# Kernel tuning notes

Hardware: AMD Instinct MI355X
Metric: run time of the kernel (lower is better)

Reference implementation:

```python
"""Hybrid parallel-head-group backbone for a diffusion / flow-matching generator over latent tokens.

Four trunk layers. In each layer one RMSNorm + adaLN-modulated input feeds a single combined input
projection whose columns are split among four parallel token mixers, each a quarter of the mixing width:
  A  bidirectional chunked gated linear attention (GLA, low-rank data-dependent forget gate), 4 heads
  B  Conformer convolution module (GLU -> depthwise conv width 31 -> LayerNorm -> swish)
  C  short gated convolution (B * conv3(C * h))
  D  multi-head latent attention (low-rank q / kv, decoupled 2-D axial rotary key), 4 heads
Mixer outputs are concatenated and pass through one output projection, followed by an adaLN-gated
residual add and an adaLN-modulated SwiGLU FFN. Context tokens are an un-noised prefix using the same
weights, modulated by c_ctx, and read only context; latent tokens read context and latent.

Inputs:  x (BATCH, SEQ, D_MODEL), c (BATCH, D_MODEL), ctx (BATCH, CTX_LEN, D_MODEL), c_ctx (D_MODEL,),
         per-layer parameters stacked on a leading DEPTH axis.
Output:  latent stream (BATCH, SEQ, D_MODEL) after the final RMSNorm.
"""
import jax, jax.numpy as jnp
from jax import lax
import numpy as np

D_MODEL = 2048
BATCH = 2
SEQ = 4096
DEPTH = 4

GRID_W = 64
CTX_LEN = 256
EPS = 1e-6

D_MIX = D_MODEL
GLA_HEADS = 4
GLA_DK = 128
GLA_DV = 128
GLA_W = GLA_HEADS * GLA_DV
GLA_GATE_RANK = 16
GLA_GATE_NORM = 16.0
GLA_CHUNK = 64
CONF_W = 512
CONF_KERNEL = 31
SC_W = 512
SC_KERNEL = 3
MLA_HEADS = 4
MLA_NOPE = 128
MLA_ROPE = 64
MLA_V = 128
MLA_Q_RANK = 384
MLA_KV_RANK = 128
Q_BLOCK = 128
AXIS_DIM = MLA_ROPE // 2
ROPE_FREQS = AXIS_DIM // 2
ROPE_BASE = 10000.0
D_FF = -(-8 * D_MODEL // (3 * 256)) * 256

IN_SIZES = (GLA_HEADS * GLA_DK, GLA_HEADS * GLA_DK, GLA_W, GLA_W, GLA_GATE_RANK, GLA_GATE_RANK,
            CONF_W, CONF_W,
            SC_W, SC_W, SC_W,
            MLA_Q_RANK, MLA_KV_RANK, MLA_ROPE)
IN_W = sum(IN_SIZES)
IN_SPLITS = tuple(int(s) for s in np.cumsum(IN_SIZES)[:-1])


def rms_norm(x, g):
    xf = x.astype(jnp.float32)
    y = xf * lax.rsqrt(jnp.mean(xf * xf, axis=-1, keepdims=True) + EPS)
    return (y * g.astype(jnp.float32)).astype(x.dtype)


def layer_norm(x, g, b):
    xf = x.astype(jnp.float32)
    mu = jnp.mean(xf, axis=-1, keepdims=True)
    xc = xf - mu
    y = xc * lax.rsqrt(jnp.mean(xc * xc, axis=-1, keepdims=True) + EPS)
    return (y * g.astype(jnp.float32) + b.astype(jnp.float32)).astype(x.dtype)


def depthwise_conv(u, w):
    return lax.conv_general_dilated(u, w[:, None, :].astype(u.dtype), window_strides=(1,), padding='SAME',
                                    dimension_numbers=('NWC', 'WIO', 'NWC'),
                                    feature_group_count=u.shape[-1])


def to_heads(t, d):
    return jnp.swapaxes(t.reshape(t.shape[0], t.shape[1], -1, d), 1, 2)


def rope_tables(L):
    rows = L // GRID_W
    row = jnp.repeat(jnp.arange(rows, dtype=jnp.float32), GRID_W)
    col = jnp.tile(jnp.arange(GRID_W, dtype=jnp.float32), rows)
    inv = ROPE_BASE ** (-jnp.arange(ROPE_FREQS, dtype=jnp.float32) * 2.0 / AXIS_DIM)
    ang = jnp.stack([row[:, None] * inv, col[:, None] * inv], axis=1)
    return jnp.cos(ang), jnp.sin(ang)


def apply_rope(t, cos, sin):
    tr = t.reshape(t.shape[:-1] + (2, 2, ROPE_FREQS)).astype(jnp.float32)
    t1, t2 = tr[..., 0, :], tr[..., 1, :]
    out = jnp.stack([t1 * cos - t2 * sin, t2 * cos + t1 * sin], axis=-2)
    return out.reshape(t.shape).astype(t.dtype)


def gla_chunked(q, k, v, logd, s0):
    """Chunked gated linear attention. q,k,logd (B,H,L,DK); v (B,H,L,DV); s0 (B,H,DK,DV).
    S_t = diag(exp(logd_t)) S_{t-1} + k_t^T v_t ; o_t = q_t S_t. Returns (o, S_final)."""
    q, k, v, logd = (t.astype(jnp.float32) for t in (q, k, v, logd))
    b_, h_, L, _ = q.shape
    n = L // GLA_CHUNK

    def chunks(t):
        return jnp.moveaxis(t.reshape(b_, h_, n, GLA_CHUNK, t.shape[-1]), 2, 0)

    idx = jnp.arange(GLA_CHUNK)
    lower = (idx[:, None] >= idx[None, :])[..., None]

    def step(s, inp):
        qi, ki, vi, gi = inp
        bcum = jnp.cumsum(gi, axis=2)
        o_inter = jnp.einsum('bhcd,bhde->bhce', qi * jnp.exp(bcum), s)
        diff = bcum[:, :, :, None, :] - bcum[:, :, None, :, :]
        decay = jnp.where(lower, jnp.exp(jnp.minimum(diff, 0.0)), 0.0)
        scores = jnp.einsum('bhid,bhjd,bhijd->bhij', qi, ki, decay)
        o_intra = jnp.einsum('bhij,bhje->bhie', scores, vi)
        blast = bcum[:, :, -1:, :]
        s_new = jnp.exp(blast[:, :, 0, :])[..., None] * s + jnp.einsum(
            'bhcd,bhce->bhde', ki * jnp.exp(blast - bcum), vi)
        return s_new, o_inter + o_intra

    s_fin, oc = lax.scan(step, s0.astype(jnp.float32), (chunks(q), chunks(k), chunks(v), chunks(logd)))
    return jnp.moveaxis(oc, 0, 2).reshape(b_, h_, L, -1), s_fin


def gla_mixer(zc, zl, fg_up, fg_b, onorm_g, need_ctx):
    def prep(z):
        q, k, v, g, lr_f, lr_b = z
        q = to_heads(q, GLA_DK) * (GLA_DK ** -0.5)
        lds = [to_heads(jax.nn.log_sigmoid((lr @ fg_up[d] + fg_b[d]).astype(jnp.float32)) / GLA_GATE_NORM,
                        GLA_DK) for d, lr in enumerate((lr_f, lr_b))]
        return q, to_heads(k, GLA_DK), to_heads(v, GLA_DV), g, lds

    qc, kc, vc, gc, ldc = prep(zc)
    ql, kl, vl, gl, ldl = prep(zl)
    flip = lambda t: jnp.flip(t, axis=2)
    zero = jnp.zeros(qc.shape[:2] + (GLA_DK, GLA_DV), jnp.float32)
    oc_f, s_cf = gla_chunked(qc, kc, vc, ldc[0], zero)
    ol_f, _ = gla_chunked(ql, kl, vl, ldl[0], s_cf)
    oc_b, s_cb = gla_chunked(flip(qc), flip(kc), flip(vc), flip(ldc[1]), zero)
    ol_b, _ = gla_chunked(flip(ql), flip(kl), flip(vl), flip(ldl[1]), s_cb)

    def finish(o, g):
        o = rms_norm(o, onorm_g)
        o = jnp.swapaxes(o, 1, 2).reshape(g.shape[0], g.shape[1], GLA_W)
        return (o * jax.nn.silu(g.astype(jnp.float32))).astype(g.dtype)

    out_l = finish(ol_f + flip(ol_b), gl)
    out_c = finish(oc_f + flip(oc_b), gc) if need_ctx else None
    return out_c, out_l


def conformer_conv(a, gate, dw, dw_b, ln_g, ln_b):
    u = a * jax.nn.sigmoid(gate)
    u = depthwise_conv(u, dw) + dw_b
    return jax.nn.silu(layer_norm(u, ln_g, ln_b))


def short_conv(bg, cg, h, dw):
    return bg * depthwise_conv(cg * h, dw)


def block_attention(qn, qr, kn, kr, v):
    """qn (B,Lq,H,NOPE), qr (B,Lq,H,ROPE), kn (B,Lk,H,NOPE), kr (B,Lk,ROPE) shared over heads,
    v (B,Lk,H,V). Dense softmax swept over 128-query blocks. Returns (B,Lq,H*V)."""
    b_, lq, h_, _ = qn.shape
    nb = lq // Q_BLOCK
    scale = (MLA_NOPE + MLA_ROPE) ** -0.5

    def blk(args):
        qn_b, qr_b = args
        s = jnp.einsum('bqhd,bkhd->bhqk', qn_b, kn) + jnp.einsum('bqhr,bkr->bhqk', qr_b, kr)
        p = jax.nn.softmax(s.astype(jnp.float32) * scale, axis=-1).astype(v.dtype)
        return jnp.einsum('bhqk,bkhd->bqhd', p, v)

    split = lambda t: jnp.moveaxis(t.reshape(b_, nb, Q_BLOCK, h_, t.shape[-1]), 1, 0)
    out = lax.map(blk, (split(qn), split(qr)))
    return jnp.moveaxis(out, 0, 1).reshape(b_, lq, h_ * MLA_V)


def mla_mixer(zc, zl, q_norm_g, kv_norm_g, w_uq, w_ukv, cos, sin, need_ctx):
    def project(z):
        cq, ckv, kr = z
        b_, n = cq.shape[:2]
        q = (rms_norm(cq, q_norm_g) @ w_uq).reshape(b_, n, MLA_HEADS, MLA_NOPE + MLA_ROPE)
        kv = (rms_norm(ckv, kv_norm_g) @ w_ukv).reshape(b_, n, MLA_HEADS, MLA_NOPE + MLA_V)
        return q[..., :MLA_NOPE], q[..., MLA_NOPE:], kv[..., :MLA_NOPE], kr, kv[..., MLA_NOPE:]

    qn_c, qr_c, kn_c, kr_c, v_c = project(zc)
    qn_l, qr_l, kn_l, kr_l, v_l = project(zl)
    qr_l = apply_rope(qr_l, cos[:, None], sin[:, None])
    kr_l = apply_rope(kr_l, cos, sin)
    out_l = block_attention(qn_l, qr_l, jnp.concatenate([kn_c, kn_l], axis=1),
                            jnp.concatenate([kr_c, kr_l], axis=1), jnp.concatenate([v_c, v_l], axis=1))
    out_c = block_attention(qn_c, qr_c, kn_c, kr_c, v_c) if need_ctx else None
    return out_c, out_l


def swiglu(h, w1, w3, w2):
    return (jax.nn.silu(h @ w1) * (h @ w3)) @ w2


def trunk_layer(x, ctx, mod_l, mod_c, p, cos, sin, need_ctx):
    sh1, sc1, g1, sh2, sc2, g2 = jnp.split(mod_l[:, None, :], 6, axis=-1)
    csh1, csc1, cg1, csh2, csc2, cg2 = jnp.split(mod_c, 6, axis=-1)
    n_ctx = ctx.shape[1]
    hl = rms_norm(x, p['norm1_g']) * (1 + sc1) + sh1
    hc = rms_norm(ctx, p['norm1_g']) * (1 + csc1) + csh1
    z = jnp.concatenate([hc, hl], axis=1) @ p['w_in']
    zc = jnp.split(z[:, :n_ctx], IN_SPLITS, axis=-1)
    zl = jnp.split(z[:, n_ctx:], IN_SPLITS, axis=-1)

    gla_c, gla_l = gla_mixer(zc[0:6], zl[0:6], p['gla_fg_up'], p['gla_fg_b'], p['gla_onorm_g'], need_ctx)
    conf = lambda zz: conformer_conv(zz[6], zz[7], p['conf_dw'], p['conf_dw_b'], p['conf_ln_g'], p['conf_ln_b'])
    sconv = lambda zz: short_conv(zz[8], zz[9], zz[10], p['sc_dw'])
    mla_c, mla_l = mla_mixer(zc[11:14], zl[11:14], p['mla_q_norm_g'], p['mla_kv_norm_g'],
                             p['mla_w_uq'], p['mla_w_ukv'], cos, sin, need_ctx)

    o_l = jnp.concatenate([gla_l, conf(zl), sconv(zl), mla_l], axis=-1) @ p['w_out']
    x = x + g1 * o_l
    x = x + g2 * swiglu(rms_norm(x, p['norm2_g']) * (1 + sc2) + sh2, p['ffn_w1'], p['ffn_w3'], p['ffn_w2'])
    if need_ctx:
        o_c = jnp.concatenate([gla_c, conf(zc), sconv(zc), mla_c], axis=-1) @ p['w_out']
        ctx = ctx + cg1 * o_c
        ctx = ctx + cg2 * swiglu(rms_norm(ctx, p['norm2_g']) * (1 + csc2) + csh2,
                                 p['ffn_w1'], p['ffn_w3'], p['ffn_w2'])
    return x, ctx


def setup_inputs(seed: int = 0) -> dict:
    key = jax.random.key(seed)
    ks = iter(jax.random.split(key, 32))
    D = D_MODEL
    nrm = lambda shape, scale: jax.random.normal(next(ks), shape, jnp.float32) * scale
    gain = lambda shape: 1.0 + nrm(shape, 0.05)
    return {
        "x": nrm((BATCH, SEQ, D), 1.0),
        "c": nrm((BATCH, D), 1.0),
        "ctx": nrm((BATCH, CTX_LEN, D), 1.0),
        "c_ctx": nrm((D,), 1.0),
        "norm1_g": gain((DEPTH, D)),
        "w_mod": nrm((DEPTH, D, 6 * D), 0.5 * D ** -0.5),
        "b_mod": nrm((DEPTH, 6 * D), 0.02),
        "w_in": nrm((DEPTH, D, IN_W), D ** -0.5),
        "gla_fg_up": nrm((DEPTH, 2, GLA_GATE_RANK, GLA_HEADS * GLA_DK), GLA_GATE_RANK ** -0.5),
        "gla_fg_b": nrm((DEPTH, 2, GLA_HEADS * GLA_DK), 0.1),
        "gla_onorm_g": gain((DEPTH, GLA_DV)),
        "conf_dw": nrm((DEPTH, CONF_KERNEL, CONF_W), CONF_KERNEL ** -0.5),
        "conf_dw_b": nrm((DEPTH, CONF_W), 0.02),
        "conf_ln_g": gain((DEPTH, CONF_W)),
        "conf_ln_b": nrm((DEPTH, CONF_W), 0.02),
        "sc_dw": nrm((DEPTH, SC_KERNEL, SC_W), SC_KERNEL ** -0.5),
        "mla_q_norm_g": gain((DEPTH, MLA_Q_RANK)),
        "mla_kv_norm_g": gain((DEPTH, MLA_KV_RANK)),
        "mla_w_uq": nrm((DEPTH, MLA_Q_RANK, MLA_HEADS * (MLA_NOPE + MLA_ROPE)), MLA_Q_RANK ** -0.5),
        "mla_w_ukv": nrm((DEPTH, MLA_KV_RANK, MLA_HEADS * (MLA_NOPE + MLA_V)), MLA_KV_RANK ** -0.5),
        "w_out": nrm((DEPTH, D_MIX, D), D_MIX ** -0.5),
        "norm2_g": gain((DEPTH, D)),
        "ffn_w1": nrm((DEPTH, D, D_FF), D ** -0.5),
        "ffn_w3": nrm((DEPTH, D, D_FF), D ** -0.5),
        "ffn_w2": nrm((DEPTH, D_FF, D), D_FF ** -0.5),
        "final_norm_g": gain((D,)),
    }


def reference(x, c, ctx, c_ctx, norm1_g, w_mod, b_mod, w_in, gla_fg_up, gla_fg_b, gla_onorm_g,
              conf_dw, conf_dw_b, conf_ln_g, conf_ln_b, sc_dw, mla_q_norm_g, mla_kv_norm_g,
              mla_w_uq, mla_w_ukv, w_out, norm2_g, ffn_w1, ffn_w3, ffn_w2, final_norm_g):
    cos, sin = rope_tables(x.shape[1])
    c_act = jax.nn.silu(c)
    cc_act = jax.nn.silu(c_ctx)
    for i in range(DEPTH):
        mod_l = c_act @ w_mod[i] + b_mod[i]
        mod_c = cc_act @ w_mod[i] + b_mod[i]
        p = dict(norm1_g=norm1_g[i], w_in=w_in[i], gla_fg_up=gla_fg_up[i], gla_fg_b=gla_fg_b[i],
                 gla_onorm_g=gla_onorm_g[i], conf_dw=conf_dw[i], conf_dw_b=conf_dw_b[i],
                 conf_ln_g=conf_ln_g[i], conf_ln_b=conf_ln_b[i], sc_dw=sc_dw[i],
                 mla_q_norm_g=mla_q_norm_g[i], mla_kv_norm_g=mla_kv_norm_g[i], mla_w_uq=mla_w_uq[i],
                 mla_w_ukv=mla_w_ukv[i], w_out=w_out[i], norm2_g=norm2_g[i], ffn_w1=ffn_w1[i],
                 ffn_w3=ffn_w3[i], ffn_w2=ffn_w2[i])
        x, ctx = trunk_layer(x, ctx, mod_l, mod_c, p, cos, sin, need_ctx=(i < DEPTH - 1))
    return rms_norm(x, final_norm_g)
```

## Files before the change

kernel.hip:

```cpp
#include <hip/hip_runtime.h>
#include <cstdio>
#include <cstdint>

#ifndef MK_MULTI
#define MK_MULTI 0
#endif

#ifndef PH_MASK
#define PH_MASK 0xFFFFFFFFu
#endif
#define PHM(b) ((PH_MASK >> (b)) & 1u)
#ifndef PROBE_ID
#define PROBE_ID 0
#endif
#define PREP(id) (PROBE_ID == (id) ? 2 : 1)
#define LAS __attribute__((address_space(3)))
#define GAS __attribute__((address_space(1)))
typedef unsigned short bf16_t;
typedef short bf16x8 __attribute__((ext_vector_type(8)));
typedef short s16x4 __attribute__((ext_vector_type(4)));
typedef float f32x4 __attribute__((ext_vector_type(4)));
typedef float f32x2 __attribute__((ext_vector_type(2)));
typedef float f32x16 __attribute__((ext_vector_type(16)));
typedef unsigned u32x4 __attribute__((ext_vector_type(4)));
typedef unsigned u32x2 __attribute__((ext_vector_type(2)));

constexpr int DM = 2048, NB = 2, SEQ = 4096, CTX = 256, DEPTH = 4, DFF = 5632;
constexpr int ML = NB * SEQ, MC = NB * CTX, MT = ML + MC;
constexpr int INW = 5216, INWP = 5376;
constexpr int ZQ = 0, ZK = 512, ZV = 1024, ZG = 1536, ZLR = 2048, ZCA = 2080, ZCG = 2592, ZSB = 3104, ZSC = 3616, ZSH = 4128, ZCQ = 4640, ZCKV = 5024, ZKR = 5152;
constexpr int NUP = 1792, KUP = 512;
constexpr int NCH = 68;
constexpr float EPS = 1e-6f;

constexpr size_t al256(size_t x) { return (x + 255) / 256 * 256; }
constexpr size_t WS_CTL = 0, CTL_BYTES = 1u << 20;
constexpr size_t WS_ROPE = WS_CTL + CTL_BYTES;
constexpr size_t WS_MODP = WS_ROPE + 8192;
constexpr size_t WS_MODV = WS_MODP + al256((size_t)8 * 4 * 3 * 12288 * 4);
constexpr size_t WS_RSTAT = WS_MODV + al256((size_t)4 * 3 * 6 * 2048 * 4);
constexpr size_t WS_WIN = WS_RSTAT + al256((size_t)4 * MT * 2 * 4);
constexpr size_t WS_WOUT = WS_WIN + (size_t)4 * INWP * DM * 2;
constexpr size_t WS_W13 = WS_WOUT + (size_t)4 * DM * DM * 2;
constexpr size_t WS_W2 = WS_W13 + (size_t)4 * 2 * DFF * DM * 2;
constexpr size_t WS_WUP = WS_W2 + (size_t)4 * DM * DFF * 2;
constexpr size_t WS_XRES = WS_WUP + (size_t)4 * NUP * KUP * 2;
constexpr size_t WS_H = WS_XRES + (size_t)MT * DM * 4;
constexpr size_t WS_Z = WS_H + (size_t)MT * DM * 2;
constexpr size_t WS_QKV = WS_Z + (size_t)MT * INWP * 2;
constexpr size_t WS_MIX = WS_QKV + (size_t)MT * NUP * 2;
constexpr size_t WS_U = WS_MIX + (size_t)MT * DM * 2;
constexpr size_t WS_GU = WS_U + (size_t)MT * DFF * 2;
constexpr size_t WS_GD = WS_GU + (size_t)16 * NCH * 16384 * 4;
constexpr size_t WS_GS = WS_GD + (size_t)16 * NCH * 128 * 4;
constexpr size_t WS_OP = WS_GS + (size_t)16 * NCH * 16384 * 2;
constexpr size_t WS_LSE = WS_OP + (size_t)2 * ML * 512 * 4;
constexpr size_t WS_END = WS_LSE + (size_t)2 * ML * 4 * 4;

constexpr int LDS_MAIN = 131072, LDS_MISC = LDS_MAIN, LDS_BYTES = LDS_MAIN + 1024;

__device__ __forceinline__ unsigned cvt_pk_bf16(float lo, float hi) { unsigned r; asm volatile("v_cvt_pk_bf16_f32 %0, %1, %2" : "=v"(r) : "v"(lo), "v"(hi)); return r; }
__device__ __forceinline__ float bf2f(unsigned short b) { return __uint_as_float(((unsigned)b) << 16); }
__device__ __forceinline__ float bflo(unsigned w) { return __uint_as_float(w << 16); }
__device__ __forceinline__ float bfhi(unsigned w) { return __uint_as_float(w & 0xffff0000u); }
__device__ __forceinline__ unsigned short f2bf(float f) { return (unsigned short)(cvt_pk_bf16(f, 0.f) & 0xffffu); }
__device__ __forceinline__ float wave_sum(float v) {
#pragma unroll
    for (int o = 1; o < 64; o <<= 1) v += __shfl_xor(v, o);
    return v;
}
__device__ __forceinline__ float sigmoidf_(float x) { return 1.0f / (1.0f + __expf(-x)); }
__device__ __forceinline__ float siluf_(float x) { return x / (1.0f + __expf(-x)); }
__device__ __forceinline__ float dot4(const f32x4& v) { return (v[0] * v[0] + v[1] * v[1]) + (v[2] * v[2] + v[3] * v[3]); }
#define LDS_WAIT() asm volatile("s_waitcnt lgkmcnt(0)" ::: "memory")
#define VM_WAIT() asm volatile("s_waitcnt vmcnt(0)" ::: "memory")

namespace pg8 {
#define PG8_LAS __attribute__((address_space(3)))
constexpr int BM = 256, BK = 64, HALF = 128, HTB = HALF * BK * 2, STAGE_BYTES = 8 * HTB, NXCD = 8, WGM = 8;
__host__ __device__ __forceinline__ int lds_byte(int r, int c) { const int st = (r >> 4) * 2 + (c >> 5), rr = r & 15, cc = c & 31, ob = rr * 64 + cc * 2; return st * 1024 + (ob ^ (((ob >> 9) & 1) << 5)); }
__host__ __device__ __forceinline__ void stage_rc(int b, int& R, int& C) { const int st = b / 1024, sb = b % 1024, swz = sb ^ (((sb >> 9) & 1) << 5); R = (st >> 1) * 16 + swz / 64; C = (st & 1) * 32 + (swz % 64) / 2; }
__host__ __device__ __forceinline__ int perm32(int rho) { const int n = rho >> 4, i = rho & 15; return 8 * (i >> 2) + 4 * n + (i & 3); }
struct Unit { int pm, pn; };
struct Gemm { const bf16_t* A; const bf16_t* Bt; int M, N, K, lda, ldb; };
struct StaticOrder {
    int nM, nN, nwg, G, c;
    __host__ __device__ void init(int M, int N, int G_, int c_) { nM = M / BM; nN = N / BM; nwg = nM * nN; G = G_; c = c_; }
    __host__ __device__ bool next(int i, Unit& u) const {
        const long L = (long)i * G + c; if (L >= nwg) return false;
        int wgid = (int)L; { const int q = nwg / NXCD, r = nwg % NXCD, xcd = wgid % NXCD, off = wgid / NXCD; wgid = (xcd < r ? xcd * (q + 1) : r * (q + 1) + (xcd - r) * q) + off; }
        const int nig = WGM * nN, gid = wgid / nig, fm = gid * WGM, gsz = (nM - fm) < WGM ? (nM - fm) : WGM;
        u.pm = fm + ((wgid % nig) % gsz); u.pn = (wgid % nig) / gsz; return true;
    }
    __device__ __forceinline__ void a_ready(const Unit&) const {}
    __device__ __forceinline__ void done(const Unit&) const {}
};
template <class Epi, class Sched, bool ALIGN_EPI = true, bool SP2 = true>
__device__ __forceinline__ void gemm_phase(PG8_LAS unsigned char* lds, const Gemm g, const Sched& S, const Epi& E, const int tid) {
    const int wid = __builtin_amdgcn_readfirstlane(tid >> 6), lane = tid & 63, wr = wid >> 2, wc = wid & 3, fr = lane & 15, fq = lane >> 4;
    const int K = g.K, nt = K / BK;
    unsigned voffA[2], voffB[2];
#pragma unroll
    for (int i = 0; i < 2; ++i) { int R, C; stage_rc(tid * 16 + i * 8192, R, C); const int Rb = Epi::PERM ? ((R & ~31) + perm32(R & 31)) : R;
        voffA[i] = (unsigned)(R * g.lda + C) * 2u; voffB[i] = (unsigned)(Rb * g.ldb + C) * 2u; }
    const size_t kstep = (size_t)(BK * 2);
    const size_t hstepA = (size_t)HALF * g.lda * 2, hstepB = (size_t)HALF * g.ldb * 2;
    const size_t tstepA = 2 * hstepA, tstepB = 2 * hstepB;
    const unsigned ldsw = (unsigned)wid * 1024u;
    const int aoff = lds_byte(wr * 64 + fr, fq * 8), boff = lds_byte(wc * 32 + fr, fq * 8);
#define PG8_SA(b, h) (((b) * 2 + (h)) * HTB)
#define PG8_SB(b, h) ((4 + (b) * 2 + (h)) * HTB)
#define PG8_STAGE(bufoff, gbase, voff) do { _Pragma("unroll") for (int _i = 0; _i < 2; ++_i) \
        __builtin_amdgcn_global_load_lds((const unsigned*)((const char*)(gbase) + (voff)[_i]), (PG8_LAS unsigned*)(lds + (bufoff) + ldsw + _i * 8192), 16, 0, 0); } while (0)
#define PG8_LDA(dst, b, h) do { _Pragma("unroll") for (int m = 0; m < 4; ++m) _Pragma("unroll") for (int k = 0; k < 2; ++k) dst[m][k] = *(const PG8_LAS bf16x8*)(lds + PG8_SA(b, h) + aoff + m * 2048 + k * 1024); } while (0)
#define PG8_LDB(dst, b, h) do { _Pragma("unroll") for (int n = 0; n < 2; ++n) _Pragma("unroll") for (int k = 0; k < 2; ++k) dst[n][k] = *(const PG8_LAS bf16x8*)(lds + PG8_SB(b, h) + boff + n * 2048 + k * 1024); } while (0)
#define PG8_MMA(ai, bj, At, Bt) do { __builtin_amdgcn_s_setprio(1); _Pragma("unroll") for (int m = 0; m < 4; ++m) _Pragma("unroll") for (int n = 0; n < 2; ++n) _Pragma("unroll") for (int k = 0; k < 2; ++k) \
        acc[ai][bj][m][n] = __builtin_amdgcn_mfma_f32_16x16x32_bf16(Bt[n][k], At[m][k], acc[ai][bj][m][n], 0, 0, 0); __builtin_amdgcn_s_setprio(0); } while (0)
#define PG8_WAIT_V(n) asm volatile("s_waitcnt vmcnt(" #n ")" ::: "memory")
#define PG8_WAIT_L(n) asm volatile("s_waitcnt lgkmcnt(" #n ")" ::: "memory")
#define PG8_BAR __builtin_amdgcn_s_barrier()
#define PG8_SCHED __builtin_amdgcn_sched_barrier(0)
    Unit cur, nxt; int ui = 0;
    if (!S.next(0, cur)) return;
    f32x4 acc[2][2][4][2];
#pragma unroll
    for (int a = 0; a < 2; ++a)
#pragma unroll
        for (int b = 0; b < 2; ++b)
#pragma unroll
            for (int m = 0; m < 4; ++m)
#pragma unroll
                for (int n = 0; n < 2; ++n) acc[a][b][m][n] = (f32x4){0.f, 0.f, 0.f, 0.f};
    bf16x8 At[4][2], B0[2][2], B1[2][2];
    const char* cA = (const char*)g.A + (size_t)cur.pm * tstepA; const char* cB = (const char*)g.Bt + (size_t)cur.pn * tstepB;
    S.a_ready(cur);
    if constexpr (SP2) {
        PG8_STAGE(PG8_SB(0, 0), cB, voffB); PG8_STAGE(PG8_SB(0, 1), cB + hstepB, voffB); PG8_STAGE(PG8_SA(0, 0), cA, voffA); PG8_STAGE(PG8_SA(0, 1), cA + hstepA, voffA);
        if (wr == 1) PG8_BAR;
        PG8_WAIT_V(2); PG8_BAR;
        PG8_STAGE(PG8_SB(1, 0), cB + kstep, voffB); PG8_STAGE(PG8_SA(1, 0), cA + kstep, voffA); PG8_STAGE(PG8_SB(1, 1), cB + hstepB + kstep, voffB);
        PG8_WAIT_V(6); PG8_BAR;
    } else {
        PG8_STAGE(PG8_SB(0, 0), cB, voffB); PG8_STAGE(PG8_SA(0, 0), cA, voffA); PG8_STAGE(PG8_SB(0, 1), cB + hstepB, voffB); PG8_STAGE(PG8_SA(0, 1), cA + hstepA, voffA);
        if (wr == 1) PG8_BAR;
        PG8_WAIT_V(4); PG8_BAR;
        PG8_STAGE(PG8_SB(1, 0), cB + kstep, voffB); PG8_STAGE(PG8_SA(1, 0), cA + kstep, voffA); PG8_STAGE(PG8_SB(1, 1), cB + hstepB + kstep, voffB);
        PG8_WAIT_V(6); PG8_BAR;
    }
    for (;;) {
        const bool has_next = S.next(ui + 1, nxt);
        const char* nA = has_next ? (const char*)g.A + (size_t)nxt.pm * tstepA : cA; const char* nB = has_next ? (const char*)g.Bt + (size_t)nxt.pn * tstepB : cB;
        for (int t = 0; t < nt; t += 2) {
            const bool last = (t == nt - 2);
            const char* a1 = cA + (size_t)(t + 1) * kstep;
            const char* a2 = last ? nA : cA + (size_t)(t + 2) * kstep; const char* b2 = last ? nB : cB + (size_t)(t + 2) * kstep;
            const char* a3 = a2 + kstep; const char* b3 = b2 + kstep;
            if (last && has_next) S.a_ready(nxt);
            if constexpr (SP2) {
            PG8_LDB(B0, 0, 0); PG8_LDB(B1, 0, 1); PG8_SCHED; PG8_LDA(At, 0, 0); PG8_STAGE(PG8_SA(1, 1), a1 + hstepA, voffA);
            PG8_WAIT_V(8); PG8_WAIT_L(0); PG8_BAR; PG8_MMA(0, 0, At, B0); PG8_MMA(0, 1, At, B1); PG8_BAR; PG8_SCHED;
            PG8_LDA(At, 0, 1); PG8_STAGE(PG8_SB(0, 0), b2, voffB); PG8_STAGE(PG8_SB(0, 1), b2 + hstepB, voffB); PG8_STAGE(PG8_SA(0, 0), a2, voffA);
            PG8_WAIT_V(8); PG8_WAIT_L(0); PG8_BAR; PG8_MMA(1, 0, At, B0); PG8_MMA(1, 1, At, B1); PG8_BAR; PG8_SCHED;
            PG8_LDB(B0, 1, 0); PG8_LDB(B1, 1, 1); PG8_SCHED; PG8_LDA(At, 1, 0); PG8_STAGE(PG8_SA(0, 1), a2 + hstepA, voffA);
            PG8_WAIT_V(8); PG8_WAIT_L(0); PG8_BAR; PG8_MMA(0, 0, At, B0); PG8_MMA(0, 1, At, B1); PG8_BAR; PG8_SCHED;
            PG8_LDA(At, 1, 1); PG8_STAGE(PG8_SB(1, 0), b3, voffB); PG8_STAGE(PG8_SB(1, 1), b3 + hstepB, voffB); PG8_STAGE(PG8_SA(1, 0), a3, voffA);
            PG8_WAIT_V(8); PG8_WAIT_L(0); PG8_BAR; PG8_MMA(1, 0, At, B0); PG8_MMA(1, 1, At, B1); PG8_BAR; PG8_SCHED;
            } else {
            PG8_LDB(B0, 0, 0); PG8_SCHED; PG8_LDA(At, 0, 0); PG8_STAGE(PG8_SA(1, 1), a1 + hstepA, voffA);
            PG8_WAIT_L(8); PG8_BAR; PG8_WAIT_L(0); PG8_MMA(0, 0, At, B0); PG8_BAR; PG8_SCHED;
            PG8_LDB(B1, 0, 1); PG8_STAGE(PG8_SB(0, 0), b2, voffB);
            PG8_BAR; PG8_WAIT_L(0); PG8_MMA(0, 1, At, B1); PG8_BAR;
            PG8_LDA(At, 0, 1); PG8_STAGE(PG8_SA(0, 0), a2, voffA);
            PG8_BAR; PG8_WAIT_L(0); PG8_MMA(1, 0, At, B0); PG8_BAR; PG8_SCHED;
            PG8_STAGE(PG8_SB(0, 1), b2 + hstepB, voffB);
            PG8_WAIT_V(6); PG8_BAR; PG8_MMA(1, 1, At, B1); PG8_BAR;
            PG8_LDB(B0, 1, 0); PG8_SCHED; PG8_LDA(At, 1, 0); PG8_STAGE(PG8_SA(0, 1), a2 + hstepA, voffA);
            PG8_WAIT_L(8); PG8_BAR; PG8_WAIT_L(0); PG8_MMA(0, 0, At, B0); PG8_BAR; PG8_SCHED;
            PG8_LDB(B1, 1, 1); PG8_STAGE(PG8_SB(1, 0), b3, voffB);
            PG8_BAR; PG8_WAIT_L(0); PG8_MMA(0, 1, At, B1); PG8_BAR;
            PG8_LDA(At, 1, 1); PG8_STAGE(PG8_SA(1, 0), a3, voffA);
            PG8_BAR; PG8_WAIT_L(0); PG8_MMA(1, 0, At, B0); PG8_BAR; PG8_SCHED;
            PG8_STAGE(PG8_SB(1, 1), b3 + hstepB, voffB);
            PG8_WAIT_V(6); PG8_BAR; PG8_MMA(1, 1, At, B1); PG8_BAR;
            }
        }
        if constexpr (ALIGN_EPI) { if (wr == 0) PG8_BAR; }
        E(acc, cur, wr, wc, fr, fq);
        if (!has_next) break;
#pragma unroll
        for (int a = 0; a < 2; ++a)
#pragma unroll
            for (int b = 0; b < 2; ++b)
#pragma unroll
                for (int m = 0; m < 4; ++m)
#pragma unroll
                    for (int n = 0; n < 2; ++n) acc[a][b][m][n] = (f32x4){0.f, 0.f, 0.f, 0.f};
        cur = nxt; cA = nA; cB = nB; ++ui;
        if constexpr (ALIGN_EPI) { if (wr == 1) PG8_BAR; }
    }
    PG8_WAIT_V(0);
    if constexpr (!ALIGN_EPI) { if (wr == 0) PG8_BAR; }
    PG8_BAR;
#undef PG8_SA
#undef PG8_SB
#undef PG8_STAGE
#undef PG8_LDA
#undef PG8_LDB
#undef PG8_MMA
#undef PG8_WAIT_V
#undef PG8_WAIT_L
#undef PG8_BAR
#undef PG8_SCHED
}

__device__ __forceinline__ void rope8(f32x4& v0, f32x4& v1, const f32x2* cs) {
    const f32x2 c0 = cs[0], c1 = cs[1], c2 = cs[2], c3 = cs[3];
    float a, b;
    a = v0[0]; b = v0[1]; v0[0] = a * c0.x - b * c0.y; v0[1] = b * c0.x + a * c0.y;
    a = v0[2]; b = v0[3]; v0[2] = a * c1.x - b * c1.y; v0[3] = b * c1.x + a * c1.y;
    a = v1[0]; b = v1[1]; v1[0] = a * c2.x - b * c2.y; v1[1] = b * c2.x + a * c2.y;
    a = v1[2]; b = v1[3]; v1[2] = a * c3.x - b * c3.y; v1[3] = b * c3.x + a * c3.y;
}

struct EpiIn {
    static constexpr bool PERM = true;
    bf16_t* Z; float* rstat; const f32x2* rope;
    __device__ __forceinline__ void operator()(const f32x4 (&acc)[2][2][4][2], const Unit& u, int wr, int wc, int fr, int fq) const {
        const int row0 = u.pm * BM + wr * 64 + fr; const int colw0 = u.pn * BM + wc * 32;
        const bool special = (u.pn >= 18);
#pragma unroll
        for (int ai = 0; ai < 2; ++ai)
#pragma unroll
            for (int m = 0; m < 4; ++m) {
                const int row = row0 + ai * HALF + m * 16;
                bf16_t* rowp = Z + (size_t)row * INWP + colw0 + 8 * fq;
                float sq = 0.f, skv = 0.f;
#pragma unroll
                for (int bj = 0; bj < 2; ++bj) {
                    f32x4 v0 = acc[ai][bj][m][0], v1 = acc[ai][bj][m][1];
                    if (special) {
                        const int colw = colw0 + bj * HALF;
                        if (colw >= ZCQ && colw < ZCKV) sq += dot4(v0) + dot4(v1);
                        else if (colw >= ZCKV && colw < ZKR) skv += dot4(v0) + dot4(v1);
                        else if (colw >= ZKR && colw < INW && u.pm < 32) {
                            const int axis = (colw - ZKR) >> 5, t = row & (SEQ - 1), pos = axis ? (t & 63) : (t >> 6);
                            rope8(v0, v1, rope + pos * 16 + 4 * fq);
                        }
                    }
                    u32x4 w; w.x = cvt_pk_bf16(v0[0], v0[1]); w.y = cvt_pk_bf16(v0[2], v0[3]); w.z = cvt_pk_bf16(v1[0], v1[1]); w.w = cvt_pk_bf16(v1[2], v1[3]);
                    *(u32x4*)(rowp + bj * HALF) = w;
                }
                if (special) {
                    sq += __shfl_xor(sq, 16); sq += __shfl_xor(sq, 32); skv += __shfl_xor(skv, 16); skv += __shfl_xor(skv, 32);
                    if (fq == 0) { if (sq != 0.f) atomicAdd(rstat + (size_t)row * 2, sq); if (skv != 0.f) atomicAdd(rstat + (size_t)row * 2 + 1, skv); }
                }
            }
    }
};
struct EpiUp {
    static constexpr bool PERM = true;
    bf16_t* O; const float* rstat; const f32x2* rope;
    __device__ __forceinline__ void operator()(const f32x4 (&acc)[2][2][4][2], const Unit& u, int wr, int wc, int fr, int fq) const {
        const int row0 = u.pm * BM + wr * 64 + fr; const int colw0 = u.pn * BM + wc * 32;
#pragma unroll
        for (int ai = 0; ai < 2; ++ai)
#pragma unroll
            for (int m = 0; m < 4; ++m) {
                const int row = row0 + ai * HALF + m * 16;
                const f32x2 ss = *(const f32x2*)(rstat + (size_t)row * 2);
                const float rq = rsqrtf(ss.x * (1.0f / 384.0f) + EPS), rkv = rsqrtf(ss.y * (1.0f / 128.0f) + EPS);
                bf16_t* rowp = O + (size_t)row * NUP + colw0 + 8 * fq;
#pragma unroll
                for (int bj = 0; bj < 2; ++bj) {
                    const int colw = colw0 + bj * HALF;
                    const float sc = colw < 768 ? rq : rkv;
                    f32x4 v0 = acc[ai][bj][m][0] * sc, v1 = acc[ai][bj][m][1] * sc;
                    if (colw < 768 && u.pm < 32) {
                        const int within = colw % 192;
                        if (within >= 128) { const int axis = (within - 128) >> 5, t = row & (SEQ - 1), pos = axis ? (t & 63) : (t >> 6); rope8(v0, v1, rope + pos * 16 + 4 * fq); }
                    }
                    u32x4 w; w.x = cvt_pk_bf16(v0[0], v0[1]); w.y = cvt_pk_bf16(v0[2], v0[3]); w.z = cvt_pk_bf16(v1[0], v1[1]); w.w = cvt_pk_bf16(v1[2], v1[3]);
                    *(u32x4*)(rowp + bj * HALF) = w;
                }
            }
    }
};
struct EpiRes {
    static constexpr bool PERM = false;
    const float* base_lat; const float* base_ctx; float* out; const float* gate;
    __device__ __forceinline__ void operator()(const f32x4 (&acc)[2][2][4][2], const Unit& u, int wr, int wc, int fr, int fq) const {
        const int row0 = u.pm * BM + wr * 64 + fr, col0 = u.pn * BM + wc * 32 + 4 * fq;
        const int r = u.pm < 16 ? 0 : (u.pm < 32 ? 1 : 2);
        const float* gp = gate + (size_t)r * 6 * DM + col0;
        f32x4 gv[2][2];
#pragma unroll
        for (int bj = 0; bj < 2; ++bj)
#pragma unroll
            for (int n = 0; n < 2; ++n) gv[bj][n] = *(const f32x4*)(gp + bj * HALF + n * 16);
#pragma unroll
        for (int ai = 0; ai < 2; ++ai)
#pragma unroll
            for (int m = 0; m < 4; ++m) {
                const int row = row0 + ai * HALF + m * 16;
                const float* bp = (u.pm < 32 ? base_lat + (size_t)row * DM : base_ctx + (size_t)(row - ML) * DM) + col0;
                float* op = out + (size_t)row * DM + col0;
#pragma unroll
                for (int bj = 0; bj < 2; ++bj)
#pragma unroll
                    for (int n = 0; n < 2; ++n) { const f32x4 b = *(const f32x4*)(bp + bj * HALF + n * 16); *(f32x4*)(op + bj * HALF + n * 16) = b + gv[bj][n] * acc[ai][bj][m][n]; }
            }
    }
};
struct EpiSwiglu {
    static constexpr bool PERM = true;
    bf16_t* U;
    __device__ __forceinline__ void operator()(const f32x4 (&acc)[2][2][4][2], const Unit& u, int wr, int wc, int fr, int fq) const {
        const int row0 = u.pm * BM + wr * 64 + fr, oc = u.pn * HALF + wc * 32 + 8 * fq;
#pragma unroll
        for (int ai = 0; ai < 2; ++ai)
#pragma unroll
            for (int m = 0; m < 4; ++m) {
                const int row = row0 + ai * HALF + m * 16;
                float o[8];
#pragma unroll
                for (int n = 0; n < 2; ++n)
#pragma unroll
                    for (int j = 0; j < 4; ++j) { const float a = acc[ai][0][m][n][j], b = acc[ai][1][m][n][j]; o[n * 4 + j] = a * b * __builtin_amdgcn_rcpf(1.0f + __builtin_amdgcn_exp2f(-1.4426950408889634f * a)); }
                u32x4 w; w.x = cvt_pk_bf16(o[0], o[1]); w.y = cvt_pk_bf16(o[2], o[3]); w.z = cvt_pk_bf16(o[4], o[5]); w.w = cvt_pk_bf16(o[6], o[7]);
                *(u32x4*)(U + (size_t)row * DFF + oc) = w;
            }
    }
};
}

#define XB_TMO      128
#define XB_XCNT(j)  (256  + 64 * (j))
#define XB_XSUB(j)  (1280 + 64 * (j))
#define XB_XGEN(j)  (2304 + 64 * (j))
#define XB_TOP      3328
#define XB_TOPGEN   3392
#define XCD_BAR_WORDS 3456
#define XB_SPIN_CAP (1u << 18)
__device__ __forceinline__ unsigned xb_ld(unsigned* p)              { return __hip_atomic_load(p, __ATOMIC_RELAXED, __HIP_MEMORY_SCOPE_AGENT); }
__device__ __forceinline__ unsigned xb_add(unsigned* p, unsigned v) { return __hip_atomic_fetch_add(p, v, __ATOMIC_RELAXED, __HIP_MEMORY_SCOPE_AGENT); }
__device__ __forceinline__ unsigned xb_xcc_id() { return (unsigned)__builtin_amdgcn_s_getreg((3 << 11) | 20) & 0xFu; }
#define XB_SPIN(cond, bar) do { unsigned _sp = 0; while (cond) { __builtin_amdgcn_s_sleep(1); \
    if ((++_sp & 255u) == 0u) { if (xb_ld(&(bar)[XB_TMO])) break; if (_sp > XB_SPIN_CAP) { atomicAdd(&(bar)[XB_TMO], 1u); break; } } } } while (0)
struct XcdBarrier { unsigned* bar; unsigned x; volatile LAS unsigned* st; };
__device__ __forceinline__ XcdBarrier xcd_barrier_post(unsigned* bar, volatile LAS unsigned* st) {
    XcdBarrier b; b.bar = bar; b.x = xb_xcc_id(); b.st = st;
    if (threadIdx.x == 0) (void)xb_add(&bar[XB_XCNT(b.x)], 1u);
    return b;
}
__device__ __forceinline__ void xcd_barrier_complete(unsigned* bar, unsigned x, unsigned& nloc, unsigned& nx) {
    const unsigned G = gridDim.x * gridDim.y * gridDim.z;
    unsigned sum, cnt, mine, sp = 0u;
    for (;;) {
        sum = 0u; cnt = 0u; mine = 0u;
#pragma unroll
        for (unsigned j = 0; j < 16; ++j) { const unsigned c = xb_ld(&bar[XB_XCNT(j)]); sum += c; cnt += (c > 0u) ? 1u : 0u; mine = (j == x) ? c : mine; }
        if (sum == G) break;
        __builtin_amdgcn_s_sleep(1);
        if ((++sp & 255u) == 0u) { if (xb_ld(&bar[XB_TMO])) break; if (sp > XB_SPIN_CAP) { atomicAdd(&bar[XB_TMO], 1u); break; } }
    }
    nloc = mine > 0u ? mine : 1u; nx = cnt > 0u ? cnt : 1u;
}
__device__ __forceinline__ void xcd_barrier(const XcdBarrier& b) {
    asm volatile("s_waitcnt vmcnt(0)" ::: "memory");
    __syncthreads();
    if (threadIdx.x == 0) {
        unsigned* bar = b.bar;
        __builtin_amdgcn_s_waitcnt(0);
        unsigned nloc = b.st[0], nx = b.st[1];
        if (nloc == 0u) { xcd_barrier_complete(bar, b.x, nloc, nx); b.st[0] = nloc; b.st[1] = nx; }
        const unsigned old = xb_add(&bar[XB_XSUB(b.x)], 1u);
        const unsigned gen = old / nloc;
        if (old + 1u == (gen + 1u) * nloc) {
            __builtin_amdgcn_fence(__ATOMIC_RELEASE, "agent");
            asm volatile("s_waitcnt vmcnt(0)" ::: "memory");
            const unsigned og = xb_add(&bar[XB_TOP], 1u);
            const unsigned tg = og / nx;
            if (og + 1u == (tg + 1u) * nx) xb_add(&bar[XB_TOPGEN], 1u);
            else XB_SPIN(xb_ld(&bar[XB_TOPGEN]) == tg, bar);
            __builtin_amdgcn_fence(__ATOMIC_ACQUIRE, "agent");
            xb_add(&bar[XB_XGEN(b.x)], 1u);
            asm volatile("s_waitcnt vmcnt(0)" ::: "memory");
        } else {
            XB_SPIN(xb_ld(&bar[XB_XGEN(b.x)]) == gen, bar);
            __builtin_amdgcn_fence(__ATOMIC_ACQUIRE, "agent");
            asm volatile("s_waitcnt vmcnt(0)" ::: "memory");
        }
    }
    __syncthreads();
}

struct Params {
    const float *x, *c, *ctx, *c_ctx, *norm1_g, *w_mod, *b_mod, *w_in, *fg_up, *fg_b, *onorm_g, *conf_dw, *conf_dw_b, *conf_ln_g, *conf_ln_b, *sc_dw,
                *qn_g, *kvn_g, *w_uq, *w_ukv, *w_out, *norm2_g, *w1, *w3, *w2, *final_g;
    float* out; unsigned char* ws; int ph_lo, ph_hi;
};

template <class RowMap>
__device__ __forceinline__ void transpose_item64(const float* W, int N, bf16_t* WT, int ldk, int kofs, const RowMap& rm, const float* gain, LAS unsigned* scr, int item, int lane) {
    const int nblk = (N + 63) >> 6, kb = item / nblk, nb = item % nblk, k0 = 64 * kb, n0 = 64 * nb;
    const bool nvalid = (n0 + lane) < N;
    const float* src = W + (size_t)k0 * N + n0 + (nvalid ? lane : 0);
    float v[64];
#pragma unroll
    for (int kk = 0; kk < 64; ++kk) v[kk] = src[(size_t)kk * N];
    if (gain) {
#pragma unroll
        for (int kk = 0; kk < 64; ++kk) v[kk] *= gain[k0 + kk];
    }
#pragma unroll
    for (int j = 0; j < 32; ++j) scr[lane * 33 + j] = cvt_pk_bf16(v[2 * j], v[2 * j + 1]);
    LDS_WAIT(); asm volatile("" ::: "memory");
    const int c = lane & 7;
#pragma unroll
    for (int j = 0; j < 8; ++j) { const int n = (lane >> 3) + 8 * j;
        if (n0 + n < N) { const LAS unsigned* q = scr + n * 33 + 4 * c; u32x4 o; o.x = q[0]; o.y = q[1]; o.z = q[2]; o.w = q[3];
            *(u32x4*)(WT + (size_t)rm(n0 + n) * ldk + kofs + k0 + 8 * c) = o; } }
    LDS_WAIT(); asm volatile("" ::: "memory");
}
struct RmId { __device__ __forceinline__ int operator()(int n) const { return n; } };
struct RmIn { __device__ __forceinline__ int operator()(int n) const { if (n < ZKR) return n; const int rc = n - ZKR, a = rc >> 5, hf = (rc >> 4) & 1, i = rc & 15; return ZKR + a * 32 + 2 * i + hf; } };
struct RmUq { __device__ __forceinline__ int operator()(int n) const { const int hd = n / 192, within = n % 192; if (within < 128) return n; const int rc = within - 128, a = rc >> 5, hf = (rc >> 4) & 1, i = rc & 15; return hd * 192 + 128 + a * 32 + 2 * i + hf; } };
struct RmOff { int off; __device__ __forceinline__ int operator()(int n) const { return off + n; } };
struct RmFf { int off; __device__ __forceinline__ int operator()(int n) const { return (n >> 7) * 256 + off + (n & 127); } };

struct Frame {
    LAS unsigned char* lds; int tid, lane, wave, G, bid; unsigned char* ws; const Params* p;
};

__device__ __forceinline__ void phase_p0a(const Params& P, LAS unsigned char* lds, int tid, int lane, int wave, int G, int bid) {
    unsigned char* ws = P.ws;
    const int gw = bid * 8 + wave, NGW = G * 8;
    const int gt = bid * 512 + tid, NGT = G * 512;
    LAS float* act = (LAS float*)(lds + 8 * 8448);
    for (int i = tid; i < 3 * DM; i += 512) { const int r = i / DM, k = i % DM; const float v = r < 2 ? P.c[r * DM + k] : P.c_ctx[k]; act[i] = v / (1.0f + expf(-v)); }
    __syncthreads();
    {
        float* modp = (float*)(ws + WS_MODP);
        for (int it = gw; it < 4 * 48 * 8; it += NGW) {
            const int layer = it / 384, rem = it % 384, cb = rem / 8, ks = rem % 8;
            const int col0 = cb * 256 + lane * 4;
            const float* Wp = P.w_mod + ((size_t)layer * DM + (size_t)ks * 256) * 12288 + col0;
            const LAS float* a0 = act + ks * 256;
            f32x4 s0 = {0.f, 0.f, 0.f, 0.f}, s1 = s0, s2 = s0;
#pragma unroll 16
            for (int k = 0; k < 256; ++k) { const f32x4 w = *(const f32x4*)(Wp + (size_t)k * 12288); s0 += w * a0[k]; s1 += w * a0[DM + k]; s2 += w * a0[2 * DM + k]; }
            float* o = modp + (((size_t)ks * 4 + layer) * 3) * 12288 + col0;
            *(f32x4*)(o) = s0; *(f32x4*)(o + 12288) = s1; *(f32x4*)(o + 2 * 12288) = s2;
        }
    }
    {
        LAS unsigned* scr = (LAS unsigned*)(lds + wave * 8448);
        constexpr int I_IN = (DM / 64) * ((INW + 63) / 64), I_OUT = (DM / 64) * (DM / 64), I_FF = (DM / 64) * (DFF / 64), I_W2 = (DFF / 64) * (DM / 64), I_UQ = (384 / 64) * (768 / 64), I_UKV = (128 / 64) * (1024 / 64);
        constexpr int PER_LAYER = I_IN + I_OUT + 2 * I_FF + I_W2 + I_UQ + I_UKV;
        for (int it = gw; it < 4 * PER_LAYER; it += NGW) {
            const int layer = it / PER_LAYER; int r = it % PER_LAYER;
            if (r < I_IN) { transpose_item64(P.w_in + (size_t)layer * DM * INW, INW, (bf16_t*)(ws + WS_WIN) + (size_t)layer * INWP * DM, DM, 0, RmIn{}, nullptr, scr, r, lane); continue; } r -= I_IN;
            if (r < I_OUT) { transpose_item64(P.w_out + (size_t)layer * DM * DM, DM, (bf16_t*)(ws + WS_WOUT) + (size_t)layer * DM * DM, DM, 0, RmId{}, nullptr, scr, r, lane); continue; } r -= I_OUT;
            if (r < I_FF) { transpose_item64(P.w1 + (size_t)layer * DM * DFF, DFF, (bf16_t*)(ws + WS_W13) + (size_t)layer * 2 * DFF * DM, DM, 0, RmFf{0}, nullptr, scr, r, lane); continue; } r -= I_FF;
            if (r < I_FF) { transpose_item64(P.w3 + (size_t)layer * DM * DFF, DFF, (bf16_t*)(ws + WS_W13) + (size_t)layer * 2 * DFF * DM, DM, 0, RmFf{128}, nullptr, scr, r, lane); continue; } r -= I_FF;
            if (r < I_W2) { transpose_item64(P.w2 + (size_t)layer * DFF * DM, DM, (bf16_t*)(ws + WS_W2) + (size_t)layer * DM * DFF, DFF, 0, RmId{}, nullptr, scr, r, lane); continue; } r -= I_W2;
            if (r < I_UQ) { transpose_item64(P.w_uq + (size_t)layer * 384 * 768, 768, (bf16_t*)(ws + WS_WUP) + (size_t)layer * NUP * KUP, KUP, 0, RmUq{}, P.qn_g + layer * 384, scr, r, lane); continue; } r -= I_UQ;
            transpose_item64(P.w_ukv + (size_t)layer * 128 * 1024, 1024, (bf16_t*)(ws + WS_WUP) + (size_t)layer * NUP * KUP, KUP, 384, RmOff{768}, P.kvn_g + layer * 128, scr, r, lane);
        }
    }
    {
        constexpr int PADW = (INWP - INW) * DM / 8;
        for (int i = gt; i < 4 * PADW; i += NGT) { const int layer = i / PADW, j = i % PADW;
            *(u32x4*)((bf16_t*)(ws + WS_WIN) + ((size_t)layer * INWP + INW) * DM + (size_t)j * 8) = (u32x4){0u, 0u, 0u, 0u}; }
        constexpr int ZQ_ = 768 * 16, ZKV_ = 1024 * 48;
        for (int i = gt; i < 4 * (ZQ_ + ZKV_); i += NGT) { const int layer = i / (ZQ_ + ZKV_), j = i % (ZQ_ + ZKV_);
            bf16_t* WU = (bf16_t*)(ws + WS_WUP) + (size_t)layer * NUP * KUP;
            if (j < ZQ_) *(u32x4*)(WU + (size_t)(j >> 4) * KUP + 384 + (j & 15) * 8) = (u32x4){0u, 0u, 0u, 0u};
            else { const int jj = j - ZQ_; *(u32x4*)(WU + (size_t)(768 + jj / 48) * KUP + (jj % 48) * 8) = (u32x4){0u, 0u, 0u, 0u}; } }
    }
    {
        f32x2* rope = (f32x2*)(ws + WS_ROPE);
        for (int i = gt; i < 1024; i += NGT) { const int pos = i >> 4, f = i & 15; const float inv = powf(10000.0f, -(float)f * 2.0f / 32.0f); const float ang = (float)pos * inv; rope[i] = (f32x2){cosf(ang), sinf(ang)}; }
        float* rs = (float*)(ws + WS_RSTAT);
        for (int i = gt; i < 4 * MT * 2; i += NGT) rs[i] = 0.f;
    }
}
__device__ __forceinline__ void phase_p0b(const Params& P, int tid, int G, int bid) {
    const float* modp = (const float*)(P.ws + WS_MODP); float* modv = (float*)(P.ws + WS_MODV);
    for (int i = bid * 512 + tid; i < 4 * 3 * 12288; i += G * 512) {
        const int layer = i / (3 * 12288), rem = i % (3 * 12288), r = rem / 12288, c12 = rem % 12288, j = c12 / DM, col = c12 % DM;
        float s = P.b_mod[layer * 12288 + c12];
#pragma unroll
        for (int ks = 0; ks < 8; ++ks) s += modp[(((size_t)ks * 4 + layer) * 3 + r) * 12288 + c12];
        if (j == 1) s = P.norm1_g[layer * DM + col] * (1.0f + s);
        if (j == 4) s = P.norm2_g[layer * DM + col] * (1.0f + s);
        modv[(((size_t)layer * 3 + r) * 6 + j) * DM + col] = s;
    }
}

__device__ __forceinline__ void phase_norm(const float* xlat, const float* xctx, const float* modl  , int jg, int jsh, bf16_t* H, int nrows, int lane, int wave, int G, int bid) {
    const int rpw = (nrows + G - 1) / G;
    int cur = -1; f32x4 gsv[8], shv[8];
    for (int k = wave; k < rpw; k += 8) {
        const int row = bid * rpw + k; if (row >= nrows) break;
        const int r = row < SEQ ? 0 : (row < ML ? 1 : 2);
        if (r != cur) { cur = r; const float* gp = modl + ((size_t)r * 6 + jg) * DM; const float* sp = modl + ((size_t)r * 6 + jsh) * DM;
#pragma unroll
            for (int j = 0; j < 8; ++j) { gsv[j] = *(const f32x4*)(gp + (lane + 64 * j) * 4); shv[j] = *(const f32x4*)(sp + (lane + 64 * j) * 4); } }
        const float* xr = row < ML ? xlat + (size_t)row * DM : xctx + (size_t)(row - ML) * DM;
        f32x4 v[8]; float ss = 0.f;
#pragma unroll
        for (int j = 0; j < 8; ++j) { v[j] = *(const f32x4*)(xr + (lane + 64 * j) * 4); ss += dot4(v[j]); }
        const float rstd = rsqrtf(wave_sum(ss) * (1.0f / DM) + EPS);
        bf16_t* hr = H + (size_t)row * DM;
#pragma unroll
        for (int j = 0; j < 8; ++j) { const f32x4 o = v[j] * rstd * gsv[j] + shv[j]; u32x2 w; w.x = cvt_pk_bf16(o[0], o[1]); w.y = cvt_pk_bf16(o[2], o[3]); *(u32x2*)(hr + (lane + 64 * j) * 4) = w; }
    }
}
__device__ __forceinline__ void phase_final(const float* X, const float* g, float* out, int lane, int wave, int G, int bid) {
    for (int row = bid * 8 + wave; row < ML; row += G * 8) {
        const float* xr = X + (size_t)row * DM; f32x4 v[8]; float ss = 0.f;
#pragma unroll
        for (int j = 0; j < 8; ++j) { v[j] = *(const f32x4*)(xr + (lane + 64 * j) * 4); ss += dot4(v[j]); }
        const float rstd = rsqrtf(wave_sum(ss) * (1.0f / DM) + EPS);
#pragma unroll
        for (int j = 0; j < 8; ++j) { const f32x4 gg = *(const f32x4*)(g + (lane + 64 * j) * 4); *(f32x4*)(out + (size_t)row * DM + (lane + 64 * j) * 4) = v[j] * rstd * gg; }
    }
}

constexpr int GL_L = 0;
constexpr int GL_QT = 33792;
constexpr int GL_KT = 51200;
constexpr int GL_PP = 68608;
constexpr int GL_VT = 77824;
constexpr int GL_FG = 96256;
constexpr int GL_LR = 104960;
__device__ __forceinline__ int gla_row0(int b, int id) { return id < 4 ? ML + b * CTX + id * 64 : b * SEQ + (id - 4) * 64; }
__device__ __forceinline__ void gla_load_vT(LAS unsigned char* lds, const bf16_t* Z, int row0, int h, int tid) {
    const int t = tid >> 3, eg = (tid & 7) * 16;
    const u32x4* src = (const u32x4*)(Z + (size_t)(row0 + t) * INWP + ZV + h * 128 + eg);
    const u32x4 a = src[0], b = src[1];
    LAS bf16_t* VT = (LAS bf16_t*)(lds + GL_VT);
    const unsigned w[8] = {a.x, a.y, a.z, a.w, b.x, b.y, b.z, b.w};
#pragma unroll
    for (int i = 0; i < 8; ++i) { VT[(eg + 2 * i) * 72 + t] = (bf16_t)(w[i] & 0xffffu); VT[(eg + 2 * i + 1) * 72 + t] = (bf16_t)(w[i] >> 16); }
}
__device__ __forceinline__ void gla_decay(LAS unsigned char* lds, const bf16_t* Z, const float* fgup  , const float* fgb  , int row0, int h, int dir, int tid) {
    LAS float* FG = (LAS float*)(lds + GL_FG); LAS float* FB = FG + 2048; LAS float* LR = (LAS float*)(lds + GL_LR); LAS float* L = (LAS float*)(lds + GL_L);
    { const int r = tid >> 5, d4 = (tid & 31) * 4; *(LAS f32x4*)(FG + r * 128 + d4) = *(const f32x4*)(fgup + r * 512 + h * 128 + d4); }
    if (tid < 32) *(LAS f32x4*)(FB + tid * 4) = *(const f32x4*)(fgb + h * 128 + tid * 4);
    if (tid < 128) { const int t = tid >> 1, hf = tid & 1; const u32x4 w = *(const u32x4*)(Z + (size_t)(row0 + t) * INWP + ZLR + dir * 16 + hf * 8);
        LAS float* o = LR + t * 16 + hf * 8; o[0] = bflo(w.x); o[1] = bfhi(w.x); o[2] = bflo(w.y); o[3] = bfhi(w.y); o[4] = bflo(w.z); o[5] = bfhi(w.z); o[6] = bflo(w.w); o[7] = bfhi(w.w); }
    __syncthreads();
    {
        const int t = tid >> 3, dg = (tid & 7) * 16;
        f32x4 a[4];
#pragma unroll
        for (int q = 0; q < 4; ++q) a[q] = *(const LAS f32x4*)(FB + dg + 4 * q);
#pragma unroll
        for (int r = 0; r < 16; ++r) { const float lr = LR[t * 16 + r];
#pragma unroll
            for (int q = 0; q < 4; ++q) a[q] += *(const LAS f32x4*)(FG + r * 128 + dg + 4 * q) * lr; }
#pragma unroll
        for (int q = 0; q < 4; ++q) { f32x4 o;
#pragma unroll
            for (int j = 0; j < 4; ++j) { const float x = a[q][j]; o[j] = (fminf(x, 0.f) - log1pf(expf(-fabsf(x)))) * (1.0f / 16.0f); }
            *(LAS f32x4*)(L + t * 132 + dg + 4 * q) = o; }
    }
    __syncthreads();
    if (tid < 128) { float run = 0.f;
        if (dir == 0) { for (int t = 0; t < 64; ++t) { run += L[t * 132 + tid]; L[t * 132 + tid] = run; } }
        else { for (int t = 63; t >= 0; --t) { run += L[t * 132 + tid]; L[t * 132 + tid] = run; } } }
    __syncthreads();
}
__device__ __forceinline__ void gla_g1_item(LAS unsigned char* lds, const Params& P, int layer, int item, int tid, int lane, int wave) {
    const bf16_t* Z = (const bf16_t*)(P.ws + WS_Z);
    const int id = item % NCH, dir = (item / NCH) & 1, h = (item / (2 * NCH)) & 3, b = item / (8 * NCH);
    const int seq = (b * 4 + h) * 2 + dir, row0 = gla_row0(b, id);
    gla_load_vT(lds, Z, row0, h, tid);
    gla_decay(lds, Z, P.fg_up + ((size_t)layer * 2 + dir) * 16 * 512, P.fg_b + ((size_t)layer * 2 + dir) * 512, row0, h, dir, tid);
    LAS float* L = (LAS float*)(lds + GL_L); LAS bf16_t* KH = (LAS bf16_t*)(lds + GL_QT);
    const int tl = dir == 0 ? 63 : 0;
    {
        const int t = tid >> 3, dg = (tid & 7) * 16;
        const u32x4* src = (const u32x4*)(Z + (size_t)(row0 + t) * INWP + ZK + h * 128 + dg);
        const u32x4 a = src[0], bq = src[1]; const unsigned w[8] = {a.x, a.y, a.z, a.w, bq.x, bq.y, bq.z, bq.w};
#pragma unroll
        for (int i = 0; i < 8; ++i) { const int d = dg + 2 * i;
            const float e0 = __expf(L[tl * 132 + d] - L[t * 132 + d]), e1 = __expf(L[tl * 132 + d + 1] - L[t * 132 + d + 1]);
            KH[d * 72 + t] = f2bf(bflo(w[i]) * e0); KH[(d + 1) * 72 + t] = f2bf(bfhi(w[i]) * e1); }
        if (tid < 128) ((float*)(P.ws + WS_GD))[((size_t)seq * NCH + id) * 128 + tid] = __expf(L[tl * 132 + tid]);
    }
    __syncthreads();
    {
        const LAS bf16_t* VT = (const LAS bf16_t*)(lds + GL_VT);
        const int eb = wave >> 1, r32 = lane & 31, hi = lane >> 5;
        float* U = (float*)(P.ws + WS_GU) + ((size_t)seq * NCH + id) * 16384;
#pragma unroll
        for (int q = 0; q < 2; ++q) { const int db = 2 * (wave & 1) + q; f32x16 acc = {};
#pragma unroll
            for (int kk = 0; kk < 4; ++kk) { const bf16x8 av = *(const LAS bf16x8*)(VT + (32 * eb + r32) * 72 + 16 * kk + 8 * hi), bv = *(const LAS bf16x8*)(KH + (32 * db + r32) * 72 + 16 * kk + 8 * hi);
                acc = __builtin_amdgcn_mfma_f32_32x32x16_bf16(av, bv, acc, 0, 0, 0); }
#pragma unroll
            for (int r = 0; r < 16; ++r) { const int e = 32 * eb + (r & 3) + 8 * (r >> 2) + 4 * hi; U[e * 128 + 32 * db + r32] = acc[r]; } }
    }
    __syncthreads();
}
__device__ __forceinline__ void gla_g2(const Params& P, int tid, int G, int bid) {
    const float* U = (const float*)(P.ws + WS_GU); const float* Dv = (const float*)(P.ws + WS_GD); bf16_t* S = (bf16_t*)(P.ws + WS_GS);
    for (int slot = bid * 512 + tid; slot < 16 * 8192; slot += G * 512) {
        const int seq = slot >> 13, el = (slot & 8191) * 2, d = el & 127, dir = seq & 1;
        float s0 = 0.f, s1 = 0.f;
#pragma unroll 4
        for (int p = 0; p < NCH; ++p) {
            const int id = dir == 0 ? p : (p < 4 ? 3 - p : 71 - p);
            const size_t base = ((size_t)seq * NCH + id);
            *(unsigned*)(S + base * 16384 + el) = cvt_pk_bf16(s0, s1);
            const f32x2 u = *(const f32x2*)(U + base * 16384 + el), dd = *(const f32x2*)(Dv + base * 128 + d);
            s0 = dd.x * s0 + u.x; s1 = dd.y * s1 + u.y;
        }
    }
}
__device__ __forceinline__ void gla_g3_item(LAS unsigned char* lds, const Params& P, int layer, int item, int tid, int lane, int wave) {
    const bf16_t* Z = (const bf16_t*)(P.ws + WS_Z);
    const int id = item % NCH, h = (item / NCH) & 3, b = item / (4 * NCH);
    const int row0 = gla_row0(b, id);
    gla_load_vT(lds, Z, row0, h, tid);
    LAS float* L = (LAS float*)(lds + GL_L); LAS bf16_t* QT = (LAS bf16_t*)(lds + GL_QT); LAS bf16_t* KT = (LAS bf16_t*)(lds + GL_KT); LAS bf16_t* PP = (LAS bf16_t*)(lds + GL_PP);
    const LAS bf16_t* VT = (const LAS bf16_t*)(lds + GL_VT);
    const int r32 = lane & 31, hi = lane >> 5, rb = wave >> 2, cb = wave & 3;
    f32x16 o = {};
    for (int dir = 0; dir < 2; ++dir) {
        const int seq = (b * 4 + h) * 2 + dir;
        const bf16_t* Sg = (const bf16_t*)(P.ws + WS_GS) + ((size_t)seq * NCH + id) * 16384 + (size_t)(32 * cb + r32) * 128 + 8 * hi;
        bf16x8 sf[8];
#pragma unroll
        for (int kk = 0; kk < 8; ++kk) sf[kk] = *(const bf16x8*)(Sg + 16 * kk);
        gla_decay(lds, Z, P.fg_up + ((size_t)layer * 2 + dir) * 16 * 512, P.fg_b + ((size_t)layer * 2 + dir) * 512, row0, h, dir, tid);
        {
            const int t = tid >> 3, dg = (tid & 7) * 16;
            const u32x4* qs = (const u32x4*)(Z + (size_t)(row0 + t) * INWP + ZQ + h * 128 + dg); const u32x4* ks = (const u32x4*)(Z + (size_t)(row0 + t) * INWP + ZK + h * 128 + dg);
            const u32x4 qa = qs[0], qb = qs[1], ka = ks[0], kb = ks[1];
            const unsigned qw[8] = {qa.x, qa.y, qa.z, qa.w, qb.x, qb.y, qb.z, qb.w}, kw[8] = {ka.x, ka.y, ka.z, ka.w, kb.x, kb.y, kb.z, kb.w};
            unsigned qo[8], ko[8];
#pragma unroll
            for (int i = 0; i < 8; ++i) { const float b0 = L[t * 132 + dg + 2 * i], b1 = L[t * 132 + dg + 2 * i + 1];
                const float eq0 = __expf(b0) * 0.08838834764831845f, eq1 = __expf(b1) * 0.08838834764831845f, ek0 = __expf(fminf(-b0, 80.f)), ek1 = __expf(fminf(-b1, 80.f));
                qo[i] = cvt_pk_bf16(bflo(qw[i]) * eq0, bfhi(qw[i]) * eq1); ko[i] = cvt_pk_bf16(bflo(kw[i]) * ek0, bfhi(kw[i]) * ek1); }
            *(LAS u32x4*)(QT + t * 136 + dg) = (u32x4){qo[0], qo[1], qo[2], qo[3]}; *(LAS u32x4*)(QT + t * 136 + dg + 8) = (u32x4){qo[4], qo[5], qo[6], qo[7]};
            *(LAS u32x4*)(KT + t * 136 + dg) = (u32x4){ko[0], ko[1], ko[2], ko[3]}; *(LAS u32x4*)(KT + t * 136 + dg + 8) = (u32x4){ko[4], ko[5], ko[6], ko[7]};
        }
        __syncthreads();
        {
            const int bi = wave >> 1, fr = lane & 15, fq = lane >> 4;
#pragma unroll
            for (int q = 0; q < 2; ++q) { const int bj = 2 * (wave & 1) + q; f32x4 acc = {0.f, 0.f, 0.f, 0.f};
#pragma unroll
                for (int kk = 0; kk < 4; ++kk) { const bf16x8 av = *(const LAS bf16x8*)(QT + (16 * bi + fr) * 136 + 32 * kk + 8 * fq), bv = *(const LAS bf16x8*)(KT + (16 * bj + fr) * 136 + 32 * kk + 8 * fq);
                    acc = __builtin_amdgcn_mfma_f32_16x16x32_bf16(av, bv, acc, 0, 0, 0); }
                const int jt = 16 * bj + fr;
#pragma unroll
                for (int r = 0; r < 4; ++r) { const int it = 16 * bi + 4 * fq + r; const bool keep = dir == 0 ? (jt <= it) : (jt >= it); PP[it * 72 + jt] = f2bf(keep ? acc[r] : 0.f); } }
        }
        __syncthreads();
        {
#pragma unroll
            for (int kk = 0; kk < 4; ++kk) { const bf16x8 av = *(const LAS bf16x8*)(PP + (32 * rb + r32) * 72 + 16 * kk + 8 * hi), bv = *(const LAS bf16x8*)(VT + (32 * cb + r32) * 72 + 16 * kk + 8 * hi);
                o = __builtin_amdgcn_mfma_f32_32x32x16_bf16(av, bv, o, 0, 0, 0); }
#pragma unroll
            for (int kk = 0; kk < 8; ++kk) { const bf16x8 av = *(const LAS bf16x8*)(QT + (32 * rb + r32) * 136 + 16 * kk + 8 * hi);
                o = __builtin_amdgcn_mfma_f32_32x32x16_bf16(av, sf[kk], o, 0, 0, 0); }
        }
        __syncthreads();
    }
#pragma unroll
    for (int r = 0; r < 16; ++r) { const int t = 32 * rb + (r & 3) + 8 * (r >> 2) + 4 * hi; L[t * 132 + 32 * cb + r32] = o[r]; }
    __syncthreads();
    {
        const int t = tid >> 3, eg = (tid & 7) * 16;
        f32x4 v[4]; float ss = 0.f;
#pragma unroll
        for (int q = 0; q < 4; ++q) { v[q] = *(const LAS f32x4*)(L + t * 132 + eg + 4 * q); ss += dot4(v[q]); }
        ss += __shfl_xor(ss, 1); ss += __shfl_xor(ss, 2); ss += __shfl_xor(ss, 4);
        const float rstd = rsqrtf(ss * (1.0f / 128.0f) + EPS);
        const u32x4* gs = (const u32x4*)(Z + (size_t)(row0 + t) * INWP + ZG + h * 128 + eg); const u32x4 ga = gs[0], gb = gs[1];
        const unsigned gw[8] = {ga.x, ga.y, ga.z, ga.w, gb.x, gb.y, gb.z, gb.w};
        const float* og = P.onorm_g + layer * 128 + eg;
        unsigned ow[8];
#pragma unroll
        for (int i = 0; i < 8; ++i) { const float g0 = bflo(gw[i]), g1 = bfhi(gw[i]);
            const float o0 = v[i >> 1][(i & 1) * 2] * rstd * og[2 * i] * siluf_(g0), o1 = v[i >> 1][(i & 1) * 2 + 1] * rstd * og[2 * i + 1] * siluf_(g1);
            ow[i] = cvt_pk_bf16(o0, o1); }
        bf16_t* mp = (bf16_t*)(P.ws + WS_MIX) + (size_t)(row0 + t) * DM + h * 128 + eg;
        *(u32x4*)(mp) = (u32x4){ow[0], ow[1], ow[2], ow[3]}; *(u32x4*)(mp + 8) = (u32x4){ow[4], ow[5], ow[6], ow[7]};
    }
    __syncthreads();
}

__device__ __forceinline__ void conf_item(LAS unsigned char* lds, const Params& P, int layer, int item, int tid, int lane, int wave) {
    const bf16_t* Z = (const bf16_t*)(P.ws + WS_Z);
    const int r0 = item * 16;
    const int s0 = r0 < ML ? (r0 & ~(SEQ - 1)) : ML + ((r0 - ML) & ~(CTX - 1)), s1 = s0 + (r0 < ML ? SEQ : CTX);
    LAS float* UB = (LAS float*)lds;
    LAS float* YB = (LAS float*)(lds + 46 * 512 * 4);
    const int c = tid;
    for (int i = 0; i < 46; ++i) { const int row = r0 - 15 + i; float u = 0.f;
        if (row >= s0 && row < s1) { const float a = bf2f(Z[(size_t)row * INWP + ZCA + c]), g = bf2f(Z[(size_t)row * INWP + ZCG + c]); u = a * sigmoidf_(g); }
        UB[i * 512 + c] = u; }
    float w[31];
#pragma unroll
    for (int j = 0; j < 31; ++j) w[j] = P.conf_dw[((size_t)layer * 31 + j) * 512 + c];
    const float bias = P.conf_dw_b[layer * 512 + c];
    LDS_WAIT();
#pragma unroll
    for (int g8 = 0; g8 < 2; ++g8) {
        float win[38];
#pragma unroll
        for (int i = 0; i < 38; ++i) win[i] = UB[(g8 * 8 + i) * 512 + c];
#pragma unroll
        for (int r = 0; r < 8; ++r) { float y = bias;
#pragma unroll
            for (int j = 0; j < 31; ++j) y += w[j] * win[r + j];
            YB[(g8 * 8 + r) * 512 + c] = y; }
    }
    __syncthreads();
    {
        const float* lg = P.conf_ln_g + layer * 512 + 8 * lane; const float* lb = P.conf_ln_b + layer * 512 + 8 * lane;
        const f32x4 g0 = *(const f32x4*)lg, g1 = *(const f32x4*)(lg + 4), b0 = *(const f32x4*)lb, b1 = *(const f32x4*)(lb + 4);
#pragma unroll
        for (int q = 0; q < 2; ++q) { const int t = 2 * wave + q;
            f32x4 y0 = *(const LAS f32x4*)(YB + t * 512 + 8 * lane), y1 = *(const LAS f32x4*)(YB + t * 512 + 8 * lane + 4);
            const float mean = wave_sum((y0[0] + y0[1]) + (y0[2] + y0[3]) + (y1[0] + y1[1]) + (y1[2] + y1[3])) * (1.0f / 512.0f);
            y0 = y0 - mean; y1 = y1 - mean;
            const float rstd = rsqrtf(wave_sum(dot4(y0) + dot4(y1)) * (1.0f / 512.0f) + EPS);
            y0 = y0 * rstd * g0 + b0; y1 = y1 * rstd * g1 + b1;
            u32x4 o; o.x = cvt_pk_bf16(siluf_(y0[0]), siluf_(y0[1])); o.y = cvt_pk_bf16(siluf_(y0[2]), siluf_(y0[3])); o.z = cvt_pk_bf16(siluf_(y1[0]), siluf_(y1[1])); o.w = cvt_pk_bf16(siluf_(y1[2]), siluf_(y1[3]));
            *(u32x4*)((bf16_t*)(P.ws + WS_MIX) + (size_t)(r0 + t) * DM + 512 + 8 * lane) = o; }
    }
    __syncthreads();
}
__device__ __forceinline__ void sconv_item(const Params& P, int layer, int item, int tid) {
    const bf16_t* Z = (const bf16_t*)(P.ws + WS_Z);
    const int row = item * 16 + (tid >> 5);
    const int s0 = row < ML ? (row & ~(SEQ - 1)) : ML + ((row - ML) & ~(CTX - 1)), s1 = s0 + (row < ML ? SEQ : CTX);
#pragma unroll
    for (int q = 0; q < 2; ++q) {
        const int c0 = ((tid & 31) + 32 * q) * 8;
        float acc[8];
#pragma unroll
        for (int i = 0; i < 8; ++i) acc[i] = 0.f;
#pragma unroll
        for (int j = 0; j < 3; ++j) { const int rr = row + j - 1;
            if (rr >= s0 && rr < s1) { const u32x4 cg = *(const u32x4*)(Z + (size_t)rr * INWP + ZSC + c0), hh = *(const u32x4*)(Z + (size_t)rr * INWP + ZSH + c0);
                const float* wp = P.sc_dw + ((size_t)layer * 3 + j) * 512 + c0; const f32x4 w0 = *(const f32x4*)wp, w1 = *(const f32x4*)(wp + 4);
                const unsigned cw[4] = {cg.x, cg.y, cg.z, cg.w}, hw[4] = {hh.x, hh.y, hh.z, hh.w};
#pragma unroll
                for (int i = 0; i < 4; ++i) { const float wa = i < 2 ? w0[2 * i] : w1[2 * i - 4], wb = i < 2 ? w0[2 * i + 1] : w1[2 * i - 3];
                    acc[2 * i] += wa * bflo(cw[i]) * bflo(hw[i]); acc[2 * i + 1] += wb * bfhi(cw[i]) * bfhi(hw[i]); } } }
        const u32x4 bg = *(const u32x4*)(Z + (size_t)row * INWP + ZSB + c0); const unsigned bw[4] = {bg.x, bg.y, bg.z, bg.w};
        u32x4 o; unsigned ow[4];
#pragma unroll
        for (int i = 0; i < 4; ++i) ow[i] = cvt_pk_bf16(bflo(bw[i]) * acc[2 * i], bfhi(bw[i]) * acc[2 * i + 1]);
        o.x = ow[0]; o.y = ow[1]; o.z = ow[2]; o.w = ow[3];
        *(u32x4*)((bf16_t*)(P.ws + WS_MIX) + (size_t)row * DM + 1024 + c0) = o;
    }
}

namespace att {
constexpr int NW = 8, QBLK = 32, KVBLK = 64;
constexpr float SCALE = 0.07216878364870322f;
constexpr float THR = 8.f;
constexpr int SHM_V = KVBLK * 128 * 2, SHM_K = KVBLK * 192 * 2;
constexpr int OFF_K = 2 * SHM_V, OFF_WS = OFF_K + 2 * SHM_K, OFF_QR = OFF_WS + 2048;
#define KSWZ(row, colB) ((row) * 384 + ((colB) ^ ((((row) >> 1) & 7) << 4)))
#define SBAR() __builtin_amdgcn_sched_barrier(0)
__device__ __forceinline__ int crow(int r, int hi) { return (r & 3) + 8 * (r >> 2) + 4 * hi; }
__device__ __forceinline__ void partialSM(f32x16& p0, f32x16& p1, float& m_reg, float& mn, float& alpha) {
    constexpr float C = SCALE * 1.4426950408889634f;
    float pmax = p0[0];
#pragma unroll
    for (int r = 1; r < 16; ++r) pmax = fmaxf(pmax, p0[r]);
#pragma unroll
    for (int r = 0; r < 16; ++r) pmax = fmaxf(pmax, p1[r]);
    { auto rr = __builtin_amdgcn_permlane32_swap(__float_as_uint(pmax), __float_as_uint(pmax), false, false);
      pmax = fmaxf(__uint_as_float(rr[0]), __uint_as_float(rr[1])); }
    if (__builtin_expect(__all(pmax - m_reg <= THR / SCALE), 1)) { mn = m_reg; alpha = 1.f; }
    else { mn = fmaxf(m_reg, pmax); alpha = __builtin_amdgcn_exp2f((m_reg - mn) * C); m_reg = mn; }
    const float mnC = -mn * C;
#pragma unroll
    for (int r = 0; r < 16; ++r) p0[r] = fmaf(p0[r], C, mnC);
#pragma unroll
    for (int r = 0; r < 16; ++r) p1[r] = fmaf(p1[r], C, mnC);
#pragma unroll
    for (int r = 0; r < 16; ++r) p0[r] = __builtin_amdgcn_exp2f(p0[r]);
}
__device__ __forceinline__ void finishSM(f32x16& p0, f32x16& p1, float alpha, float& l_reg, bf16x8& pa0, bf16x8& pa1, bf16x8& pa2, bf16x8& pa3) {
#pragma unroll
    for (int r = 0; r < 16; ++r) p1[r] = __builtin_amdgcn_exp2f(p1[r]);
    float ps = 0;
#pragma unroll
    for (int r = 0; r < 16; ++r) ps += p0[r];
#pragma unroll
    for (int r = 0; r < 16; ++r) ps += p1[r];
    { auto rr = __builtin_amdgcn_permlane32_swap(__float_as_uint(ps), __float_as_uint(ps), false, false);
      ps = __uint_as_float(rr[0]) + __uint_as_float(rr[1]); }
    l_reg = l_reg * alpha + ps;
#define PK4(Pv, BASE, OUT) do { unsigned a0 = cvt_pk_bf16(Pv[BASE + 0], Pv[BASE + 1]), a1 = cvt_pk_bf16(Pv[BASE + 2], Pv[BASE + 3]);   \
    unsigned b0 = cvt_pk_bf16(Pv[BASE + 4], Pv[BASE + 5]), b1 = cvt_pk_bf16(Pv[BASE + 6], Pv[BASE + 7]);                              \
    auto r0 = __builtin_amdgcn_permlane32_swap(a0, b0, false, false); auto r1 = __builtin_amdgcn_permlane32_swap(a1, b1, false, false); \
    u32x4 w = {r0[0], r1[0], r0[1], r1[1]}; OUT = *reinterpret_cast<bf16x8*>(&w); } while (0)
    PK4(p0, 0, pa0); PK4(p0, 8, pa1); PK4(p1, 0, pa2); PK4(p1, 8, pa3);
#undef PK4
}
__device__ __forceinline__ void qkt(f32x16& p0, f32x16& p1, const LAS unsigned char* Ks, const bf16x8* qr, const LAS unsigned char* qrp, int qsw, const int (&kq)[4], int hi) {
    p0 = f32x16{}; p1 = f32x16{};
#pragma unroll
    for (int d0 = 0; d0 < 12; ++d0) {
        const bf16x8 b0 = *(const LAS bf16x8*)(Ks + kq[d0 & 3] + 128 * (d0 >> 2));
        const bf16x8 b1 = *(const LAS bf16x8*)(Ks + kq[d0 & 3] + 128 * (d0 >> 2) + 32 * 384);
        bf16x8 qv; if (d0 < 8) qv = qr[d0]; else qv = *(const LAS bf16x8*)(qrp + (((2 * (d0 - 8) + hi) ^ qsw) << 4));
        p0 = __builtin_amdgcn_mfma_f32_32x32x16_bf16(b0, qv, p0, 0, 0, 0);
        p1 = __builtin_amdgcn_mfma_f32_32x32x16_bf16(b1, qv, p1, 0, 0, 0); }
}
__device__ __forceinline__ int v_st(int k, int c) { const int kk = (k & ~0xC) | ((k & 4) << 1) | ((k & 8) >> 1); return ((kk >> 3) * 4 + (c >> 5)) * 512 + ((kk & 7) * 32 + (c & 31)) * 2; }
__device__ __forceinline__ int v_rd_base(int lane) { return ((lane & 3) << 3) | (((lane >> 2) & 3) << 6) | (((lane >> 4) & 1) << 5) | (((lane >> 5) & 1) << 8); }
constexpr int v_rd_off(int d0, int ks, int half) { return d0 * 512 + ks * 4096 + half * 2048; }
template <int OFF> __device__ __forceinline__ s16x4 tr_read(int vb) {
    s16x4 r; asm volatile("ds_read_b64_tr_b16 %0, %1 offset:%2" : "=&v"(r) : "v"(vb), "i"(OFF) : "memory"); return r;
}
template <int D0> __device__ __forceinline__ void pv_one(f32x16& od, int vb, bf16x8 pa0, bf16x8 pa1, bf16x8 pa2, bf16x8 pa3) {
    const s16x4 l0 = tr_read<v_rd_off(D0, 0, 0)>(vb), h0 = tr_read<v_rd_off(D0, 0, 1)>(vb), l1 = tr_read<v_rd_off(D0, 1, 0)>(vb), h1 = tr_read<v_rd_off(D0, 1, 1)>(vb);
    const s16x4 l2 = tr_read<v_rd_off(D0, 2, 0)>(vb), h2 = tr_read<v_rd_off(D0, 2, 1)>(vb), l3 = tr_read<v_rd_off(D0, 3, 0)>(vb), h3 = tr_read<v_rd_off(D0, 3, 1)>(vb);
    asm volatile("s_waitcnt lgkmcnt(0)" ::: "memory"); SBAR();
#define PK(Lo, Hi) (bf16x8){Lo[0], Lo[1], Lo[2], Lo[3], Hi[0], Hi[1], Hi[2], Hi[3]}
    od = __builtin_amdgcn_mfma_f32_32x32x16_bf16(pa0, PK(l0, h0), od, 0, 0, 0);
    od = __builtin_amdgcn_mfma_f32_32x32x16_bf16(pa1, PK(l1, h1), od, 0, 0, 0);
    od = __builtin_amdgcn_mfma_f32_32x32x16_bf16(pa2, PK(l2, h2), od, 0, 0, 0);
    od = __builtin_amdgcn_mfma_f32_32x32x16_bf16(pa3, PK(l3, h3), od, 0, 0, 0);
#undef PK
}
__device__ __forceinline__ void pv_d0(f32x16* o, int vb, bf16x8 pa0, bf16x8 pa1, bf16x8 pa2, bf16x8 pa3) {
    pv_one<0>(o[0], vb, pa0, pa1, pa2, pa3); pv_one<1>(o[1], vb, pa0, pa1, pa2, pa3); pv_one<2>(o[2], vb, pa0, pa1, pa2, pa3); pv_one<3>(o[3], vb, pa0, pa1, pa2, pa3);
}
template <bool DIRECT>
__device__ __forceinline__ void attn_unit(LAS unsigned char* lds, const bf16_t* QKV, const bf16_t* Z, int qrow0, int h, int crow0, int lrow0, int t0, int NT,
                                          float* Opart, float* Lse, bf16_t* MIX, const int tid) {
    const int wid = tid >> 6, lane = tid & 63, r32 = lane & 31, hi = lane >> 5;
    LAS unsigned char* V_lds = lds; LAS unsigned char* K_lds = lds + OFF_K;
    LAS float* ws = (LAS float*)(lds + OFF_WS) + wid * 64; LAS float* li_l = ws; LAS float* al_l = ws + 32;
    float m_reg = -1e30f, l_reg = 0; f32x16 o[4] = {}; bf16x8 qr[8];
    const bf16_t* Qw = QKV + (size_t)(qrow0 + wid * QBLK + r32) * NUP + h * 192 + hi * 8;
#pragma unroll
    for (int d0 = 0; d0 < 8; ++d0) qr[d0] = *(const bf16x8*)(Qw + d0 * 16);
    LAS unsigned char* qrp = lds + OFF_QR + wid * 4096 + r32 * 128; const int qsw = (r32 >> 1) & 7;
    int kq[4];
#pragma unroll
    for (int q = 0; q < 4; ++q) kq[q] = 384 * r32 + (((2 * q + hi) ^ qsw) << 4);
#pragma unroll
    for (int d0 = 8; d0 < 12; ++d0) *(LAS bf16x8*)(qrp + (((2 * (d0 - 8) + hi) ^ qsw) << 4)) = *(const bf16x8*)(Qw + d0 * 16);
    const int sr = tid >> 4, sc = (tid & 15) * 8;
    const int vst0 = v_st(sr, sc);
    const int kst0 = KSWZ(sr, sc * 2);
    const int krst = KSWZ(tid >> 3, 256 + (tid & 7) * 16);
    const unsigned voffV = (unsigned)(sr * NUP + sc) * 2u, voffR = (unsigned)((tid >> 3) * INWP + (tid & 7) * 8) * 2u;
    const char* Vb = (const char*)(QKV + 768 + h * 256 + 128); const char* Kb = (const char*)(QKV + 768 + h * 256); const char* Rb = (const char*)(Z + ZKR);
    const int vb0 = (int)(uintptr_t)V_lds + v_rd_base(lane);
    bf16x8 vs0, vs1, ks0, ks1, ks2;
#define ROW0(kt) (((t0) + (kt)) < 4 ? crow0 + 64 * ((t0) + (kt)) : lrow0 + 64 * ((t0) + (kt) - 4))
#define SLOADV(kt) do { const size_t _r0 = (size_t)__builtin_amdgcn_readfirstlane(ROW0(kt)); const char* _v = Vb + _r0 * (NUP * 2) + voffV; \
    vs0 = *(const bf16x8*)(_v); vs1 = *(const bf16x8*)(_v + 32 * NUP * 2); } while (0)
#define SLOADK(kt) do { const size_t _r0 = (size_t)__builtin_amdgcn_readfirstlane(ROW0(kt)); const char* _k = Kb + _r0 * (NUP * 2) + voffV; \
    ks0 = *(const bf16x8*)(_k); ks1 = *(const bf16x8*)(_k + 32 * NUP * 2); ks2 = *(const bf16x8*)(Rb + _r0 * (INWP * 2) + voffR); } while (0)
#define SLOAD(kt) do { SLOADV(kt); SLOADK(kt); } while (0)
#define SWRITE(b) do { *(LAS bf16x8*)(V_lds + (b) * SHM_V + vst0) = vs0; *(LAS bf16x8*)(V_lds + (b) * SHM_V + vst0 + 8192) = vs1; \
    *(LAS bf16x8*)(K_lds + (b) * SHM_K + kst0) = ks0; *(LAS bf16x8*)(K_lds + (b) * SHM_K + kst0 + 32 * 384) = ks1; *(LAS bf16x8*)(K_lds + (b) * SHM_K + krst) = ks2; } while (0)
#define SWAIT() asm volatile("s_waitcnt vmcnt(0)" ::: "memory")
#define RESC(a) do { if (__any((a) < 1.f)) { if (hi == 0) al_l[r32] = (a); asm volatile("s_waitcnt lgkmcnt(0)" ::: "memory"); \
    _Pragma("unroll") for (int d = 0; d < 4; ++d) _Pragma("unroll") for (int r = 0; r < 16; ++r) o[d][r] *= al_l[crow(r, hi)]; } } while (0)
    f32x16 pA0, pA1, pB0, pB1; float mnA, mnB, alA, alB; bf16x8 pa0, pa1, pa2, pa3;
    SLOAD(0); SWAIT(); SWRITE(0); __syncthreads();
    qkt(pA0, pA1, K_lds, qr, qrp, qsw, kq, hi); partialSM(pA0, pA1, m_reg, mnA, alA);
    SLOAD(1);
    SWAIT(); SWRITE(1); __syncthreads();
    for (int j = 1; j + 1 < NT; j += 2) {
        SBAR(); qkt(pB0, pB1, K_lds + SHM_K, qr, qrp, qsw, kq, hi);
        finishSM(pA0, pA1, alA, l_reg, pa0, pa1, pa2, pa3); SBAR();
        SLOADV(j + 1); SBAR();
        pv_d0(o, vb0, pa0, pa1, pa2, pa3); SBAR(); SLOADK(j + 1); SBAR(); partialSM(pB0, pB1, m_reg, mnB, alB);
        __syncthreads(); SWAIT(); SWRITE(0);
        RESC(alB); __syncthreads();
        SBAR(); qkt(pA0, pA1, K_lds, qr, qrp, qsw, kq, hi);
        finishSM(pB0, pB1, alB, l_reg, pa0, pa1, pa2, pa3); SBAR();
        SLOADV(j + 2); SBAR();
        pv_d0(o, vb0 + SHM_V, pa0, pa1, pa2, pa3); SBAR(); SLOADK(j + 2); SBAR(); partialSM(pA0, pA1, m_reg, mnA, alA);
        __syncthreads(); SWAIT(); SWRITE(1);
        RESC(alA); __syncthreads();
    }
    SBAR(); qkt(pB0, pB1, K_lds + SHM_K, qr, qrp, qsw, kq, hi);
    finishSM(pA0, pA1, alA, l_reg, pa0, pa1, pa2, pa3); SBAR();
    pv_d0(o, vb0, pa0, pa1, pa2, pa3); partialSM(pB0, pB1, m_reg, mnB, alB);
    __syncthreads(); RESC(alB);
    finishSM(pB0, pB1, alB, l_reg, pa0, pa1, pa2, pa3); SBAR();
    pv_d0(o, vb0 + SHM_V, pa0, pa1, pa2, pa3);
    if (hi == 0) li_l[r32] = l_reg; asm volatile("s_waitcnt lgkmcnt(0)" ::: "memory");
    float rli[16];
#pragma unroll
    for (int r = 0; r < 16; ++r) rli[r] = __builtin_amdgcn_rcpf(li_l[crow(r, hi)]);
    const int qw0 = qrow0 + wid * QBLK;
    if constexpr (DIRECT) {
#pragma unroll
        for (int r = 0; r < 16; ++r) { const int orow = crow(r, hi);
#pragma unroll
            for (int d0 = 0; d0 < 4; ++d0) MIX[(size_t)(qw0 + orow) * DM + 1536 + h * 128 + d0 * 32 + r32] = f2bf(o[d0][r] * rli[r]); }
    } else {
#pragma unroll
        for (int r = 0; r < 16; ++r) { const int orow = crow(r, hi);
#pragma unroll
            for (int d0 = 0; d0 < 4; ++d0) Opart[(size_t)(qw0 + orow) * 512 + h * 128 + d0 * 32 + r32] = o[d0][r] * rli[r]; }
        if (hi == 0) Lse[(size_t)(qw0 + r32) * 4 + h] = m_reg * (SCALE * 1.4426950408889634f) + __builtin_amdgcn_logf(l_reg);
    }
    __syncthreads();
#undef ROW0
#undef SLOAD
#undef SWRITE
#undef SWAIT
#undef RESC
}
#undef KSWZ
#undef SBAR
}

__device__ __forceinline__ void attn_combine(const Params& P, int tid, int G, int bid) {
    const float* OP = (const float*)(P.ws + WS_OP); const float* LS = (const float*)(P.ws + WS_LSE); bf16_t* MIX = (bf16_t*)(P.ws + WS_MIX);
    for (int i = bid * 512 + tid; i < ML * 64; i += G * 512) {
        const int row = i >> 6, rem = i & 63, h = rem >> 4, cg = (rem & 15) * 8;
        const float l1 = LS[(size_t)row * 4 + h], l2 = LS[((size_t)ML + row) * 4 + h], m = fmaxf(l1, l2);
        float w1 = __builtin_amdgcn_exp2f(l1 - m), w2 = __builtin_amdgcn_exp2f(l2 - m); const float inv = 1.0f / (w1 + w2); w1 *= inv; w2 *= inv;
        const float* a = OP + (size_t)row * 512 + h * 128 + cg; const float* b = OP + ((size_t)ML + row) * 512 + h * 128 + cg;
        const f32x4 a0 = *(const f32x4*)a, a1 = *(const f32x4*)(a + 4), b0 = *(const f32x4*)b, b1 = *(const f32x4*)(b + 4);
        const f32x4 o0 = a0 * w1 + b0 * w2, o1 = a1 * w1 + b1 * w2;
        u32x4 w; w.x = cvt_pk_bf16(o0[0], o0[1]); w.y = cvt_pk_bf16(o0[2], o0[3]); w.z = cvt_pk_bf16(o1[0], o1[1]); w.w = cvt_pk_bf16(o1[2], o1[3]);
        *(u32x4*)(MIX + (size_t)row * DM + 1536 + h * 128 + cg) = w;
    }
}

constexpr int PH_PER_LAYER = 9, N_PHASES = 2 + DEPTH * PH_PER_LAYER + 1;
typedef const __attribute__((address_space(4))) Params* KParams;
__global__ void __launch_bounds__(512, 2) mk_fwd(Params Pk) {
    extern __shared__ __attribute__((aligned(16))) unsigned char lds_raw[];
    LAS unsigned char* lds = (LAS unsigned char*)lds_raw;
    const int G = gridDim.x, bid = blockIdx.x;
    KParams kp0 = (KParams)__builtin_amdgcn_kernarg_segment_ptr();
    const int wave0 = __builtin_amdgcn_readfirstlane(threadIdx.x >> 6);
#define OPQ int tid; asm volatile("v_mbcnt_lo_u32_b32 %0, -1, 0\n\tv_mbcnt_hi_u32_b32 %0, -1, %0" : "=v"(tid)); tid |= wave0 << 6; const int lane = tid & 63, wave = __builtin_amdgcn_readfirstlane(tid >> 6); (void)lane; (void)wave; \
    KParams kp = kp0; asm volatile("" : "+s"(kp)); Params P; { const __attribute__((address_space(4))) unsigned long long* _q = (const __attribute__((address_space(4))) unsigned long long*)kp; unsigned long long* _d = (unsigned long long*)&P; \
      _Pragma("unroll") for (int _i = 0; _i < (int)(sizeof(Params) / 8); ++_i) _d[_i] = _q[_i]; } unsigned char* const ws = P.ws; (void)ws;
    volatile LAS unsigned* MISC = (volatile LAS unsigned*)(lds + LDS_MISC);
    for (int u = threadIdx.x; u < 256; u += 512) ((LAS unsigned*)(lds + LDS_MISC))[u] = 0u;
    __syncthreads();
    const int lo = kp0->ph_lo, hi = kp0->ph_hi;
    XcdBarrier bar; bar.bar = (unsigned*)(kp0->ws + WS_CTL) + 1024; bar.x = 0; bar.st = nullptr;
    if (hi - lo > 1) bar = xcd_barrier_post((unsigned*)(kp0->ws + WS_CTL) + 1024, MISC + 8);
#define IN(k) (lo <= (k) && (k) < hi)
#define SEAM(k) do { if (IN(k) && IN((k) + 1)) xcd_barrier(bar); } while (0)
#define XRES ((float*)(ws + WS_XRES))
#define MODL ((const float*)(ws + WS_MODV) + (size_t)layer * 3 * 6 * DM)
#define RSTAT ((float*)(ws + WS_RSTAT) + (size_t)layer * MT * 2)
#define ROPE ((const f32x2*)(ws + WS_ROPE))
#define HB ((bf16_t*)(ws + WS_H))
#define ZB ((bf16_t*)(ws + WS_Z))
#define QKVB ((bf16_t*)(ws + WS_QKV))
#define MIXB ((bf16_t*)(ws + WS_MIX))
#define UB_ ((bf16_t*)(ws + WS_U))

    for (int rp = 0; rp < PREP(1); ++rp) { if (PHM(0) && IN(0)) { OPQ phase_p0a(P, lds, tid, lane, wave, G, bid); } if (rp + 1 < PREP(1)) { __syncthreads(); } } SEAM(0);
    if (PHM(1) && IN(1)) { OPQ phase_p0b(P, tid, G, bid); } SEAM(1);

    for (int layer = 0; layer < DEPTH; ++layer) {
        const int pb = 2 + layer * PH_PER_LAYER;
        const bool need_ctx = layer < DEPTH - 1;
        const int mrows = need_ctx ? MT : ML;

        for (int rp = 0; rp < PREP(3); ++rp) if (PHM(2) && IN(pb + 0)) { OPQ
            const float* xl = layer == 0 ? P.x : XRES; const float* xc = layer == 0 ? P.ctx : XRES + (size_t)ML * DM;
            phase_norm(xl, xc, MODL, 1, 0, HB, MT, lane, wave, G, bid); } SEAM(pb + 0);
        for (int rp = 0; rp < PREP(5); ++rp) if (PHM(3) && IN(pb + 1)) { OPQ
            pg8::Gemm g{HB, (const bf16_t*)(ws + WS_WIN) + (size_t)layer * INWP * DM, MT, INWP, DM, DM, DM}; pg8::StaticOrder S; S.init(MT, INWP, G, bid);
            pg8::EpiIn E{ZB, rp == 0 ? RSTAT : (float*)(ws + WS_OP), ROPE};
            pg8::gemm_phase<pg8::EpiIn, pg8::StaticOrder>(lds, g, S, E, tid);
        } SEAM(pb + 1);
        for (int rp = 0; rp < PREP(2); ++rp) {
        for (int rq = 0; rq < PREP(8); ++rq) if (IN(pb + 2)) { OPQ
            for (int r2 = 0; r2 < PREP(16); ++r2) if (PHM(4)) {
                pg8::Gemm g{ZB + ZCQ, (const bf16_t*)(ws + WS_WUP) + (size_t)layer * NUP * KUP, MT, NUP, KUP, INWP, KUP}; pg8::StaticOrder S; S.init(MT, NUP, G, bid);
                pg8::EpiUp E{QKVB, RSTAT, ROPE};
                pg8::gemm_phase<pg8::EpiUp, pg8::StaticOrder>(lds, g, S, E, tid);
            }
            constexpr int N_G1 = 2 * 4 * 2 * NCH, N_CF = MT / 16, N_SC = MT / 16;
            const int nup_units = (MT / 256) * (NUP / 256);
            int start = bid - (nup_units % G); if (start < 0) start += G;
            for (int it = start; it < N_G1 + N_CF + N_SC; it += G) {
                if (it < N_G1) { for (int r2 = 0; r2 < PREP(11); ++r2) if (PHM(5)) gla_g1_item(lds, P, layer, it, tid, lane, wave); }
                else if (it < N_G1 + N_CF) { for (int r2 = 0; r2 < PREP(12); ++r2) if (PHM(6)) conf_item(lds, P, layer, it - N_G1, tid, lane, wave); }
                else { for (int r2 = 0; r2 < PREP(17); ++r2) if (PHM(7)) sconv_item(P, layer, it - N_G1 - N_CF, tid); }
            }
        } SEAM(pb + 2);
        for (int rq = 0; rq < PREP(9); ++rq) if (IN(pb + 3)) { OPQ
            for (int r2 = 0; r2 < PREP(14); ++r2) if (PHM(8)) gla_g2(P, tid, G, bid);
            for (int r2 = 0; r2 < PREP(13); ++r2) if (PHM(9)) for (int u = bid; u < 256; u += G) {
                const int bh = u & 7, sub = u >> 3, b = bh >> 2, h = bh & 3, qb = sub >> 1, half = sub & 1;
                att::attn_unit<false>(lds, QKVB, ZB, b * SEQ + qb * 256, h, ML + b * CTX, b * SEQ, half * 34, 34,
                                      (float*)(ws + WS_OP) + (size_t)half * ML * 512, (float*)(ws + WS_LSE) + (size_t)half * ML * 4, MIXB, tid);
            }
        } SEAM(pb + 3);
        for (int rq = 0; rq < PREP(10); ++rq) if (IN(pb + 4)) { OPQ
            for (int r2 = 0; r2 < PREP(15); ++r2) if (PHM(10)) for (int it = bid; it < 2 * 4 * NCH; it += G) gla_g3_item(lds, P, layer, it, tid, lane, wave);
            for (int r2 = 0; r2 < PREP(18); ++r2) if (PHM(11)) attn_combine(P, tid, G, bid);
            if (PHM(12) && need_ctx) {
                int start = bid - ((2 * 4 * NCH) % G); if (start < 0) start += G;
                for (int u = start; u < 8; u += G) { const int b = u >> 2, h = u & 3;
                    att::attn_unit<true>(lds, QKVB, ZB, ML + b * CTX, h, ML + b * CTX, 0, 0, 4, nullptr, nullptr, MIXB, tid); }
            }
        } SEAM(pb + 4);
        }
        for (int rp = 0; rp < PREP(6); ++rp) if (PHM(13) && IN(pb + 5)) { OPQ
            const float* xl = layer == 0 ? P.x : XRES; const float* xc = layer == 0 ? P.ctx : XRES + (size_t)ML * DM;
            pg8::Gemm g{MIXB, (const bf16_t*)(ws + WS_WOUT) + (size_t)layer * DM * DM, mrows, DM, DM, DM, DM}; pg8::StaticOrder S; S.init(mrows, DM, G, bid);
            pg8::EpiRes E{xl, xc, rp == 0 ? XRES : (float*)(ws + WS_GU), MODL + 2 * DM};
            pg8::gemm_phase<pg8::EpiRes, pg8::StaticOrder>(lds, g, S, E, tid);
        } SEAM(pb + 5);
        for (int rp = 0; rp < PREP(3); ++rp) if (PHM(2) && IN(pb + 6)) { OPQ phase_norm(XRES, XRES + (size_t)ML * DM, MODL, 4, 3, HB, mrows, lane, wave, G, bid); } SEAM(pb + 6);
        for (int rp = 0; rp < PREP(4); ++rp) if (PHM(14) && IN(pb + 7)) { OPQ
            pg8::Gemm g{HB, (const bf16_t*)(ws + WS_W13) + (size_t)layer * 2 * DFF * DM, mrows, 2 * DFF, DM, DM, DM}; pg8::StaticOrder S; S.init(mrows, 2 * DFF, G, bid);
            pg8::EpiSwiglu E{UB_};
            pg8::gemm_phase<pg8::EpiSwiglu, pg8::StaticOrder>(lds, g, S, E, tid);
        } SEAM(pb + 7);
        for (int rp = 0; rp < PREP(7); ++rp) if (PHM(15) && IN(pb + 8)) { OPQ
            pg8::Gemm g{UB_, (const bf16_t*)(ws + WS_W2) + (size_t)layer * DM * DFF, mrows, DM, DFF, DFF, DFF}; pg8::StaticOrder S; S.init(mrows, DM, G, bid);
            pg8::EpiRes E{XRES, XRES + (size_t)ML * DM, rp == 0 ? XRES : (float*)(ws + WS_GU), MODL + 5 * DM};
            pg8::gemm_phase<pg8::EpiRes, pg8::StaticOrder>(lds, g, S, E, tid);
        } SEAM(pb + 8);
    }
    if (PHM(16) && IN(N_PHASES - 1)) { OPQ phase_final(XRES, P.final_g, P.out, lane, wave, G, bid); }
#undef IN
#undef SEAM
}

extern "C" void kernel_launch(void* const* d_in, const int* in_sizes, int n_in, void* d_out, int out_size, void* d_ws, size_t ws_size, hipStream_t stream) {
    static int grid = 0;
    if (grid == 0) {
        if (n_in != 26 || in_sizes[0] != ML * DM || out_size != ML * DM || ws_size < WS_END) {
            fprintf(stderr, "kernel_launch: shape mismatch: n_in %d in0 %d out %d ws %zu (need %zu); nothing launched\n", n_in, n_in > 0 ? in_sizes[0] : -1, out_size, ws_size, (size_t)WS_END); grid = -1; return; }
        int dev = 0, cus = 0, per_cu = 0;
        if (hipGetDevice(&dev) != hipSuccess || hipDeviceGetAttribute(&cus, hipDeviceAttributeMultiprocessorCount, dev) != hipSuccess) { fprintf(stderr, "kernel_launch: device query failed\n"); grid = -1; return; }
        if (hipFuncSetAttribute((const void*)mk_fwd, hipFuncAttributeMaxDynamicSharedMemorySize, LDS_BYTES) != hipSuccess) { fprintf(stderr, "kernel_launch: hipFuncSetAttribute failed\n"); grid = -1; return; }
        if (hipOccupancyMaxActiveBlocksPerMultiprocessor(&per_cu, (const void*)mk_fwd, 512, LDS_BYTES) != hipSuccess || per_cu < 1)
            fprintf(stderr, "kernel_launch: note: occupancy query reports %d workgroups per CU\n", per_cu);
        (void)hipGetLastError();
        grid = cus;
    }
    if (grid < 0) return;
    if (hipMemsetAsync((char*)d_ws + WS_CTL, 0, CTL_BYTES, stream) != hipSuccess) { fprintf(stderr, "kernel_launch: memset failed\n"); return; }
    Params p{};
    const float** pp = (const float**)&p;
    for (int i = 0; i < 26; ++i) pp[i] = (const float*)d_in[i];
    p.out = (float*)d_out; p.ws = (unsigned char*)d_ws;
#if MK_MULTI
    for (int ph = 0; ph < N_PHASES; ++ph) { p.ph_lo = ph; p.ph_hi = ph + 1; hipLaunchKernelGGL(mk_fwd, dim3(grid), dim3(512), LDS_BYTES, stream, p); }
#else
    p.ph_lo = 0; p.ph_hi = N_PHASES;
    hipLaunchKernelGGL(mk_fwd, dim3(grid), dim3(512), LDS_BYTES, stream, p);
#endif
    const hipError_t le = hipPeekAtLastError();
    if (le != hipSuccess) fprintf(stderr, "kernel_launch: launch failed: %s\n", hipGetErrorName(le));
}
```

Before: 5.476 ms.

## Split-K context GEMMs, fuse slab reduction into norm, restructure GLA chunk kernel

The context rows of the output-projection and FFN-down GEMMs now run as separate split-K GEMMs that write fp32 partial slabs. The following norm phase sums those slabs, applies the gated residual and writes the context residual. This spreads the small 512-row context work across more workgroups instead of leaving a ragged tile tail. The GLA chunk item is restructured to handle both directions per item, with staged K/V/Q in LDS and a register-local segmented prefix sum for the decay. The mixer item loops are also split into separate per-type loops. The changes add slab traffic, extra barriers and a more complex residual path.

```diff
diff --git a/kernel.hip b/kernel.hip
--- a/kernel.hip
+++ b/kernel.hip
@@ -81,7 +81,7 @@
 __host__ __device__ __forceinline__ int lds_byte(int r, int c) { const int st = (r >> 4) * 2 + (c >> 5), rr = r & 15, cc = c & 31, ob = rr * 64 + cc * 2; return st * 1024 + (ob ^ (((ob >> 9) & 1) << 5)); }
 __host__ __device__ __forceinline__ void stage_rc(int b, int& R, int& C) { const int st = b / 1024, sb = b % 1024, swz = sb ^ (((sb >> 9) & 1) << 5); R = (st >> 1) * 16 + swz / 64; C = (st & 1) * 32 + (swz % 64) / 2; }
 __host__ __device__ __forceinline__ int perm32(int rho) { const int n = rho >> 4, i = rho & 15; return 8 * (i >> 2) + 4 * n + (i & 3); }
-struct Unit { int pm, pn; };
+struct Unit { int pm, pn, ks; };
 struct Gemm { const bf16_t* A; const bf16_t* Bt; int M, N, K, lda, ldb; };
 struct StaticOrder {
     int nM, nN, nwg, G, c;
@@ -90,7 +90,7 @@
         const long L = (long)i * G + c; if (L >= nwg) return false;
         int wgid = (int)L; { const int q = nwg / NXCD, r = nwg % NXCD, xcd = wgid % NXCD, off = wgid / NXCD; wgid = (xcd < r ? xcd * (q + 1) : r * (q + 1) + (xcd - r) * q) + off; }
         const int nig = WGM * nN, gid = wgid / nig, fm = gid * WGM, gsz = (nM - fm) < WGM ? (nM - fm) : WGM;
-        u.pm = fm + ((wgid % nig) % gsz); u.pn = (wgid % nig) / gsz; return true;
+        u.pm = fm + ((wgid % nig) % gsz); u.pn = (wgid % nig) / gsz; u.ks = 0; return true;
     }
     __device__ __forceinline__ void a_ready(const Unit&) const {}
     __device__ __forceinline__ void done(const Unit&) const {}
@@ -132,7 +132,8 @@
 #pragma unroll
                 for (int n = 0; n < 2; ++n) acc[a][b][m][n] = (f32x4){0.f, 0.f, 0.f, 0.f};
     bf16x8 At[4][2], B0[2][2], B1[2][2];
-    const char* cA = (const char*)g.A + (size_t)cur.pm * tstepA; const char* cB = (const char*)g.Bt + (size_t)cur.pn * tstepB;
+    const size_t kspan = (size_t)K * 2;
+    const char* cA = (const char*)g.A + (size_t)cur.pm * tstepA + (size_t)cur.ks * kspan; const char* cB = (const char*)g.Bt + (size_t)cur.pn * tstepB + (size_t)cur.ks * kspan;
     S.a_ready(cur);
     if constexpr (SP2) {
         PG8_STAGE(PG8_SB(0, 0), cB, voffB); PG8_STAGE(PG8_SB(0, 1), cB + hstepB, voffB); PG8_STAGE(PG8_SA(0, 0), cA, voffA); PG8_STAGE(PG8_SA(0, 1), cA + hstepA, voffA);
@@ -149,7 +150,7 @@
     }
     for (;;) {
         const bool has_next = S.next(ui + 1, nxt);
-        const char* nA = has_next ? (const char*)g.A + (size_t)nxt.pm * tstepA : cA; const char* nB = has_next ? (const char*)g.Bt + (size_t)nxt.pn * tstepB : cB;
+        const char* nA = has_next ? (const char*)g.A + (size_t)nxt.pm * tstepA + (size_t)nxt.ks * kspan : cA; const char* nB = has_next ? (const char*)g.Bt + (size_t)nxt.pn * tstepB + (size_t)nxt.ks * kspan : cB;
         for (int t = 0; t < nt; t += 2) {
             const bool last = (t == nt - 2);
             const char* a1 = cA + (size_t)(t + 1) * kstep;
@@ -213,6 +214,13 @@
 #undef PG8_SCHED
 }
 
+struct SplitKOrder {
+    int nunits, G, c;
+    __host__ __device__ void init(int nsplit, int G_, int c_) { nunits = 16 * nsplit; G = G_; c = c_; }
+    __host__ __device__ bool next(int i, Unit& u) const { const int L = i * G + c; if (L >= nunits) return false; u.pm = L & 1; const int rest = L >> 1; u.pn = rest & 7; u.ks = rest >> 3; return true; }
+    __device__ __forceinline__ void a_ready(const Unit&) const {}
+    __device__ __forceinline__ void done(const Unit&) const {}
+};
 __device__ __forceinline__ void rope8(f32x4& v0, f32x4& v1, const f32x2* cs) {
     const f32x2 c0 = cs[0], c1 = cs[1], c2 = cs[2], c3 = cs[3];
     float a, b;
@@ -309,6 +317,21 @@
 #pragma unroll
                     for (int n = 0; n < 2; ++n) { const f32x4 b = *(const f32x4*)(bp + bj * HALF + n * 16); *(f32x4*)(op + bj * HALF + n * 16) = b + gv[bj][n] * acc[ai][bj][m][n]; }
             }
+    }
+};
+struct EpiSlab {
+    static constexpr bool PERM = false;
+    float* slab;
+    __device__ __forceinline__ void operator()(const f32x4 (&acc)[2][2][4][2], const Unit& u, int wr, int wc, int fr, int fq) const {
+        const int row0 = u.pm * BM + wr * 64 + fr, col0 = u.pn * BM + wc * 32 + 4 * fq;
+#pragma unroll
+        for (int ai = 0; ai < 2; ++ai)
+#pragma unroll
+            for (int m = 0; m < 4; ++m) { float* op = slab + ((size_t)u.ks * MC + row0 + ai * HALF + m * 16) * DM + col0;
+#pragma unroll
+                for (int bj = 0; bj < 2; ++bj)
+#pragma unroll
+                    for (int n = 0; n < 2; ++n) *(f32x4*)(op + bj * HALF + n * 16) = acc[ai][bj][m][n]; }
     }
 };
 struct EpiSwiglu {
@@ -498,16 +521,44 @@
     }
 }
 
-__device__ __forceinline__ void phase_norm(const float* xlat, const float* xctx, const float* modl  , int jg, int jsh, bf16_t* H, int nrows, int lane, int wave, int G, int bid) {
-    const int rpw = (nrows + G - 1) / G;
+__device__ __forceinline__ void phase_norm(LAS unsigned char* lds, const float* xlat, const float* xctx, const float* modl  , int jg, int jsh, bf16_t* H, bool with_ctx,
+                                           const float* slab, int nslab, const float* sgate, float* xctx_out, int tid, int lane, int wave, int G, int bid) {
+    if (with_ctx) {
+        LAS float* red = (LAS float*)lds;
+        const float* gp = modl + ((size_t)2 * 6 + jg) * DM; const float* sp = modl + ((size_t)2 * 6 + jsh) * DM;
+        for (int r0 = bid * 2; r0 < MC; r0 += G * 2) {
+            const int col = wave * 256 + lane * 4;
+            f32x4 v[2]; float ss[2];
+#pragma unroll
+            for (int q = 0; q < 2; ++q) { const int row = r0 + q;
+                v[q] = *(const f32x4*)(xctx + (size_t)row * DM + col);
+                if (nslab > 0) { f32x4 a = {0.f, 0.f, 0.f, 0.f};
+                    for (int sI = 0; sI < nslab; ++sI) a += *(const f32x4*)(slab + ((size_t)sI * MC + row) * DM + col);
+                    v[q] += *(const f32x4*)(sgate + col) * a;
+                    *(f32x4*)(xctx_out + (size_t)row * DM + col) = v[q]; }
+                ss[q] = wave_sum(dot4(v[q])); }
+            if (lane == 0) { red[wave * 2] = ss[0]; red[wave * 2 + 1] = ss[1]; }
+            __syncthreads();
+            const f32x4 gs = *(const f32x4*)(gp + col), sh = *(const f32x4*)(sp + col);
+#pragma unroll
+            for (int q = 0; q < 2; ++q) { float t = 0.f;
+#pragma unroll
+                for (int w = 0; w < 8; ++w) t += red[w * 2 + q];
+                const float rstd = rsqrtf(t * (1.0f / DM) + EPS);
+                const f32x4 o = v[q] * rstd * gs + sh; u32x2 w2; w2.x = cvt_pk_bf16(o[0], o[1]); w2.y = cvt_pk_bf16(o[2], o[3]);
+                *(u32x2*)(H + (size_t)(ML + r0 + q) * DM + col) = w2; }
+            __syncthreads();
+        }
+    }
+    const int rpw = (ML + G - 1) / G;
     int cur = -1; f32x4 gsv[8], shv[8];
     for (int k = wave; k < rpw; k += 8) {
-        const int row = bid * rpw + k; if (row >= nrows) break;
-        const int r = row < SEQ ? 0 : (row < ML ? 1 : 2);
+        const int row = bid * rpw + k; if (row >= ML) break;
+        const int r = row < SEQ ? 0 : 1;
         if (r != cur) { cur = r; const float* gp = modl + ((size_t)r * 6 + jg) * DM; const float* sp = modl + ((size_t)r * 6 + jsh) * DM;
 #pragma unroll
             for (int j = 0; j < 8; ++j) { gsv[j] = *(const f32x4*)(gp + (lane + 64 * j) * 4); shv[j] = *(const f32x4*)(sp + (lane + 64 * j) * 4); } }
-        const float* xr = row < ML ? xlat + (size_t)row * DM : xctx + (size_t)(row - ML) * DM;
+        const float* xr = xlat + (size_t)row * DM;
         f32x4 v[8]; float ss = 0.f;
 #pragma unroll
         for (int j = 0; j < 8; ++j) { v[j] = *(const f32x4*)(xr + (lane + 64 * j) * 4); ss += dot4(v[j]); }
@@ -528,83 +579,113 @@
     }
 }
 
-constexpr int GL_L = 0;
-constexpr int GL_QT = 33792;
-constexpr int GL_KT = 51200;
-constexpr int GL_PP = 68608;
-constexpr int GL_VT = 77824;
-constexpr int GL_FG = 96256;
-constexpr int GL_LR = 104960;
+constexpr int GL_RQ = 0;
+constexpr int GL_RK = 16384;
+constexpr int GL_RV = 32768;
+constexpr int GL_QT = 49152;
+constexpr int GL_KT = 66560;
+constexpr int GL_PP = 83968;
+constexpr int GL_VT = 93184;
+constexpr int GL_LR = 111616;
+constexpr int GL_TOT = 119808;
 __device__ __forceinline__ int gla_row0(int b, int id) { return id < 4 ? ML + b * CTX + id * 64 : b * SEQ + (id - 4) * 64; }
-__device__ __forceinline__ void gla_load_vT(LAS unsigned char* lds, const bf16_t* Z, int row0, int h, int tid) {
-    const int t = tid >> 3, eg = (tid & 7) * 16;
-    const u32x4* src = (const u32x4*)(Z + (size_t)(row0 + t) * INWP + ZV + h * 128 + eg);
-    const u32x4 a = src[0], b = src[1];
-    LAS bf16_t* VT = (LAS bf16_t*)(lds + GL_VT);
-    const unsigned w[8] = {a.x, a.y, a.z, a.w, b.x, b.y, b.z, b.w};
-#pragma unroll
-    for (int i = 0; i < 8; ++i) { VT[(eg + 2 * i) * 72 + t] = (bf16_t)(w[i] & 0xffffu); VT[(eg + 2 * i + 1) * 72 + t] = (bf16_t)(w[i] >> 16); }
-}
-__device__ __forceinline__ void gla_decay(LAS unsigned char* lds, const bf16_t* Z, const float* fgup  , const float* fgb  , int row0, int h, int dir, int tid) {
-    LAS float* FG = (LAS float*)(lds + GL_FG); LAS float* FB = FG + 2048; LAS float* LR = (LAS float*)(lds + GL_LR); LAS float* L = (LAS float*)(lds + GL_L);
-    { const int r = tid >> 5, d4 = (tid & 31) * 4; *(LAS f32x4*)(FG + r * 128 + d4) = *(const f32x4*)(fgup + r * 512 + h * 128 + d4); }
-    if (tid < 32) *(LAS f32x4*)(FB + tid * 4) = *(const f32x4*)(fgb + h * 128 + tid * 4);
-    if (tid < 128) { const int t = tid >> 1, hf = tid & 1; const u32x4 w = *(const u32x4*)(Z + (size_t)(row0 + t) * INWP + ZLR + dir * 16 + hf * 8);
-        LAS float* o = LR + t * 16 + hf * 8; o[0] = bflo(w.x); o[1] = bfhi(w.x); o[2] = bflo(w.y); o[3] = bfhi(w.y); o[4] = bflo(w.z); o[5] = bfhi(w.z); o[6] = bflo(w.w); o[7] = bfhi(w.w); }
-    __syncthreads();
-    {
-        const int t = tid >> 3, dg = (tid & 7) * 16;
-        f32x4 a[4];
-#pragma unroll
-        for (int q = 0; q < 4; ++q) a[q] = *(const LAS f32x4*)(FB + dg + 4 * q);
-#pragma unroll
-        for (int r = 0; r < 16; ++r) { const float lr = LR[t * 16 + r];
-#pragma unroll
-            for (int q = 0; q < 4; ++q) a[q] += *(const LAS f32x4*)(FG + r * 128 + dg + 4 * q) * lr; }
-#pragma unroll
-        for (int q = 0; q < 4; ++q) { f32x4 o;
-#pragma unroll
-            for (int j = 0; j < 4; ++j) { const float x = a[q][j]; o[j] = (fminf(x, 0.f) - log1pf(expf(-fabsf(x)))) * (1.0f / 16.0f); }
-            *(LAS f32x4*)(L + t * 132 + dg + 4 * q) = o; }
-    }
-    __syncthreads();
-    if (tid < 128) { float run = 0.f;
-        if (dir == 0) { for (int t = 0; t < 64; ++t) { run += L[t * 132 + tid]; L[t * 132 + tid] = run; } }
-        else { for (int t = 63; t >= 0; --t) { run += L[t * 132 + tid]; L[t * 132 + tid] = run; } } }
-    __syncthreads();
+template <bool WITH_Q>
+__device__ __forceinline__ void gla_stage(LAS unsigned char* lds, const bf16_t* Z, int row0, int h, int tid) {
+    const int t = tid >> 3, dg = (tid & 7) * 16;
+    const bf16_t* zr = Z + (size_t)(row0 + t) * INWP + h * 128 + dg;
+    const u32x4 k0 = *(const u32x4*)(zr + ZK), k1 = *(const u32x4*)(zr + ZK + 8), v0 = *(const u32x4*)(zr + ZV), v1 = *(const u32x4*)(zr + ZV + 8);
+    u32x4 q0 = {0u, 0u, 0u, 0u}, q1 = q0; if (WITH_Q) { q0 = *(const u32x4*)(zr + ZQ); q1 = *(const u32x4*)(zr + ZQ + 8); }
+    u32x4 l0 = {0u, 0u, 0u, 0u}, l1 = l0;
+    if (tid < 128) { const bf16_t* lp = Z + (size_t)(row0 + (tid >> 1)) * INWP + ZLR + (tid & 1) * 8; l0 = *(const u32x4*)lp; l1 = *(const u32x4*)(lp + 16); }
+    *(LAS u32x4*)(lds + GL_RK + t * 256 + dg * 2) = k0; *(LAS u32x4*)(lds + GL_RK + t * 256 + dg * 2 + 16) = k1;
+    *(LAS u32x4*)(lds + GL_RV + t * 256 + dg * 2) = v0; *(LAS u32x4*)(lds + GL_RV + t * 256 + dg * 2 + 16) = v1;
+    if (WITH_Q) { *(LAS u32x4*)(lds + GL_RQ + t * 256 + dg * 2) = q0; *(LAS u32x4*)(lds + GL_RQ + t * 256 + dg * 2 + 16) = q1; }
+    if (tid < 128) { LAS float* LR = (LAS float*)(lds + GL_LR) + (tid >> 1) * 16 + (tid & 1) * 8;
+        LR[0] = bflo(l0.x); LR[1] = bfhi(l0.x); LR[2] = bflo(l0.y); LR[3] = bfhi(l0.y); LR[4] = bflo(l0.z); LR[5] = bfhi(l0.z); LR[6] = bflo(l0.w); LR[7] = bfhi(l0.w);
+        LAS float* L1 = LR + 1024;
+        L1[0] = bflo(l1.x); L1[1] = bfhi(l1.x); L1[2] = bflo(l1.y); L1[3] = bfhi(l1.y); L1[4] = bflo(l1.z); L1[5] = bfhi(l1.z); L1[6] = bflo(l1.w); L1[7] = bfhi(l1.w); }
+}
+__device__ __forceinline__ void gla_decay_local(LAS unsigned char* lds, const float* fgup  , const float* fgb  , int h, int dir, int tid, float (&p)[16]) {
+    const int d = tid & 127, seg = tid >> 7;
+    float fg[16];
+#pragma unroll
+    for (int r = 0; r < 16; ++r) fg[r] = fgup[r * 512 + h * 128 + d];
+    const float fb = fgb[h * 128 + d];
+    const LAS float* LR = (const LAS float*)(lds + GL_LR) + dir * 1024 + seg * 256;
+#pragma unroll
+    for (int i = 0; i < 16; ++i) { float x = fb;
+#pragma unroll
+        for (int r4 = 0; r4 < 4; ++r4) { const f32x4 l = *(const LAS f32x4*)(LR + i * 16 + r4 * 4); x += l[0] * fg[r4 * 4] + l[1] * fg[r4 * 4 + 1] + l[2] * fg[r4 * 4 + 2] + l[3] * fg[r4 * 4 + 3]; }
+        p[i] = (fminf(x, 0.f) - __logf(1.0f + __expf(-fabsf(x)))) * (1.0f / 16.0f); }
+    if (dir == 0) {
+#pragma unroll
+        for (int i = 1; i < 16; ++i) p[i] += p[i - 1];
+        ((LAS float*)(lds + GL_TOT))[seg * 128 + d] = p[15];
+    } else {
+#pragma unroll
+        for (int i = 14; i >= 0; --i) p[i] += p[i + 1];
+        ((LAS float*)(lds + GL_TOT))[seg * 128 + d] = p[0];
+    }
+}
+__device__ __forceinline__ float gla_offsets(const LAS unsigned char* lds, int dir, int tid, float (&p)[16]) {
+    const int d = tid & 127, seg = tid >> 7;
+    const LAS float* T = (const LAS float*)(lds + GL_TOT) + d;
+    const float t0 = T[0], t1 = T[128], t2 = T[256], t3 = T[384];
+    float off;
+    if (dir == 0) off = (seg > 0 ? t0 : 0.f) + (seg > 1 ? t1 : 0.f) + (seg > 2 ? t2 : 0.f);
+    else off = (seg < 3 ? t3 : 0.f) + (seg < 2 ? t2 : 0.f) + (seg < 1 ? t1 : 0.f);
+#pragma unroll
+    for (int i = 0; i < 16; ++i) p[i] += off;
+    return (t0 + t1) + (t2 + t3);
+}
+__device__ __forceinline__ void gla_build_vT(LAS unsigned char* lds, int tid) {
+    const int e = tid & 127, seg = tid >> 7;
+    const LAS bf16_t* RV = (const LAS bf16_t*)(lds + GL_RV) + (16 * seg) * 128 + e;
+    unsigned w[8];
+#pragma unroll
+    for (int i = 0; i < 8; ++i) w[i] = (unsigned)RV[(2 * i) * 128] | ((unsigned)RV[(2 * i + 1) * 128] << 16);
+    LAS u32x4* dst = (LAS u32x4*)(lds + GL_VT + e * 144 + seg * 32);
+    dst[0] = (u32x4){w[0], w[1], w[2], w[3]}; dst[1] = (u32x4){w[4], w[5], w[6], w[7]};
 }
 __device__ __forceinline__ void gla_g1_item(LAS unsigned char* lds, const Params& P, int layer, int item, int tid, int lane, int wave) {
     const bf16_t* Z = (const bf16_t*)(P.ws + WS_Z);
-    const int id = item % NCH, dir = (item / NCH) & 1, h = (item / (2 * NCH)) & 3, b = item / (8 * NCH);
-    const int seq = (b * 4 + h) * 2 + dir, row0 = gla_row0(b, id);
-    gla_load_vT(lds, Z, row0, h, tid);
-    gla_decay(lds, Z, P.fg_up + ((size_t)layer * 2 + dir) * 16 * 512, P.fg_b + ((size_t)layer * 2 + dir) * 512, row0, h, dir, tid);
-    LAS float* L = (LAS float*)(lds + GL_L); LAS bf16_t* KH = (LAS bf16_t*)(lds + GL_QT);
-    const int tl = dir == 0 ? 63 : 0;
-    {
-        const int t = tid >> 3, dg = (tid & 7) * 16;
-        const u32x4* src = (const u32x4*)(Z + (size_t)(row0 + t) * INWP + ZK + h * 128 + dg);
-        const u32x4 a = src[0], bq = src[1]; const unsigned w[8] = {a.x, a.y, a.z, a.w, bq.x, bq.y, bq.z, bq.w};
-#pragma unroll
-        for (int i = 0; i < 8; ++i) { const int d = dg + 2 * i;
-            const float e0 = __expf(L[tl * 132 + d] - L[t * 132 + d]), e1 = __expf(L[tl * 132 + d + 1] - L[t * 132 + d + 1]);
-            KH[d * 72 + t] = f2bf(bflo(w[i]) * e0); KH[(d + 1) * 72 + t] = f2bf(bfhi(w[i]) * e1); }
-        if (tid < 128) ((float*)(P.ws + WS_GD))[((size_t)seq * NCH + id) * 128 + tid] = __expf(L[tl * 132 + tid]);
-    }
+    const int id = item % NCH, h = (item / NCH) & 3, b = item / (4 * NCH);
+    const int row0 = gla_row0(b, id);
+    gla_stage<false>(lds, Z, row0, h, tid);
     __syncthreads();
-    {
-        const LAS bf16_t* VT = (const LAS bf16_t*)(lds + GL_VT);
-        const int eb = wave >> 1, r32 = lane & 31, hi = lane >> 5;
-        float* U = (float*)(P.ws + WS_GU) + ((size_t)seq * NCH + id) * 16384;
-#pragma unroll
-        for (int q = 0; q < 2; ++q) { const int db = 2 * (wave & 1) + q; f32x16 acc = {};
-#pragma unroll
-            for (int kk = 0; kk < 4; ++kk) { const bf16x8 av = *(const LAS bf16x8*)(VT + (32 * eb + r32) * 72 + 16 * kk + 8 * hi), bv = *(const LAS bf16x8*)(KH + (32 * db + r32) * 72 + 16 * kk + 8 * hi);
-                acc = __builtin_amdgcn_mfma_f32_32x32x16_bf16(av, bv, acc, 0, 0, 0); }
-#pragma unroll
-            for (int r = 0; r < 16; ++r) { const int e = 32 * eb + (r & 3) + 8 * (r >> 2) + 4 * hi; U[e * 128 + 32 * db + r32] = acc[r]; } }
-    }
-    __syncthreads();
+    LAS bf16_t* KH = (LAS bf16_t*)(lds + GL_QT);
+    const LAS bf16_t* VT = (const LAS bf16_t*)(lds + GL_VT);
+    const int d = tid & 127, seg = tid >> 7;
+    for (int dir = 0; dir < 2; ++dir) {
+        const int seq = (b * 4 + h) * 2 + dir;
+        float p[16];
+        gla_decay_local(lds, P.fg_up + ((size_t)layer * 2 + dir) * 16 * 512, P.fg_b + ((size_t)layer * 2 + dir) * 512, h, dir, tid, p);
+        __syncthreads();
+        const float blast = gla_offsets(lds, dir, tid, p);
+        {
+            const LAS bf16_t* RK = (const LAS bf16_t*)(lds + GL_RK) + (16 * seg) * 128 + d;
+            unsigned w[8];
+#pragma unroll
+            for (int i = 0; i < 8; ++i) w[i] = cvt_pk_bf16(bf2f(RK[(2 * i) * 128]) * __expf(blast - p[2 * i]), bf2f(RK[(2 * i + 1) * 128]) * __expf(blast - p[2 * i + 1]));
+            LAS u32x4* dst = (LAS u32x4*)(lds + GL_QT + d * 144 + seg * 32);
+            dst[0] = (u32x4){w[0], w[1], w[2], w[3]}; dst[1] = (u32x4){w[4], w[5], w[6], w[7]};
+            if (dir == 0) gla_build_vT(lds, tid);
+            if (seg == 0) ((float*)(P.ws + WS_GD))[((size_t)seq * NCH + id) * 128 + d] = __expf(blast);
+        }
+        __syncthreads();
+        {
+            const int eb = wave >> 1, r32 = lane & 31, hi = lane >> 5;
+            float* U = (float*)(P.ws + WS_GU) + ((size_t)seq * NCH + id) * 16384;
+#pragma unroll
+            for (int q = 0; q < 2; ++q) { const int db = 2 * (wave & 1) + q; f32x16 acc = {};
+#pragma unroll
+                for (int kk = 0; kk < 4; ++kk) { const bf16x8 av = *(const LAS bf16x8*)(VT + (32 * eb + r32) * 72 + 16 * kk + 8 * hi), bv = *(const LAS bf16x8*)(KH + (32 * db + r32) * 72 + 16 * kk + 8 * hi);
+                    acc = __builtin_amdgcn_mfma_f32_32x32x16_bf16(av, bv, acc, 0, 0, 0); }
+#pragma unroll
+                for (int r = 0; r < 16; ++r) { const int e = 32 * eb + (r & 3) + 8 * (r >> 2) + 4 * hi; U[e * 128 + 32 * db + r32] = acc[r]; } }
+        }
+        __syncthreads();
+    }
 }
 __device__ __forceinline__ void gla_g2(const Params& P, int tid, int G, int bid) {
     const float* U = (const float*)(P.ws + WS_GU); const float* Dv = (const float*)(P.ws + WS_GD); bf16_t* S = (bf16_t*)(P.ws + WS_GS);
@@ -625,10 +706,13 @@
     const bf16_t* Z = (const bf16_t*)(P.ws + WS_Z);
     const int id = item % NCH, h = (item / NCH) & 3, b = item / (4 * NCH);
     const int row0 = gla_row0(b, id);
-    gla_load_vT(lds, Z, row0, h, tid);
-    LAS float* L = (LAS float*)(lds + GL_L); LAS bf16_t* QT = (LAS bf16_t*)(lds + GL_QT); LAS bf16_t* KT = (LAS bf16_t*)(lds + GL_KT); LAS bf16_t* PP = (LAS bf16_t*)(lds + GL_PP);
+    const int r32 = lane & 31, hi = lane >> 5, rb = wave >> 2, cb = wave & 3;
+    const int d = tid & 127, seg = tid >> 7;
+    const u32x4* gsrc = (const u32x4*)(Z + (size_t)(row0 + (tid >> 3)) * INWP + ZG + h * 128 + (tid & 7) * 16); const u32x4 ga = gsrc[0], gb = gsrc[1];
+    gla_stage<true>(lds, Z, row0, h, tid);
+    __syncthreads();
+    LAS bf16_t* QT = (LAS bf16_t*)(lds + GL_QT); LAS bf16_t* KT = (LAS bf16_t*)(lds + GL_KT); LAS bf16_t* PP = (LAS bf16_t*)(lds + GL_PP);
     const LAS bf16_t* VT = (const LAS bf16_t*)(lds + GL_VT);
-    const int r32 = lane & 31, hi = lane >> 5, rb = wave >> 2, cb = wave & 3;
     f32x16 o = {};
     for (int dir = 0; dir < 2; ++dir) {
         const int seq = (b * 4 + h) * 2 + dir;
@@ -636,19 +720,17 @@
         bf16x8 sf[8];
 #pragma unroll
         for (int kk = 0; kk < 8; ++kk) sf[kk] = *(const bf16x8*)(Sg + 16 * kk);
-        gla_decay(lds, Z, P.fg_up + ((size_t)layer * 2 + dir) * 16 * 512, P.fg_b + ((size_t)layer * 2 + dir) * 512, row0, h, dir, tid);
+        float p[16];
+        gla_decay_local(lds, P.fg_up + ((size_t)layer * 2 + dir) * 16 * 512, P.fg_b + ((size_t)layer * 2 + dir) * 512, h, dir, tid, p);
+        __syncthreads();
+        (void)gla_offsets(lds, dir, tid, p);
         {
-            const int t = tid >> 3, dg = (tid & 7) * 16;
-            const u32x4* qs = (const u32x4*)(Z + (size_t)(row0 + t) * INWP + ZQ + h * 128 + dg); const u32x4* ks = (const u32x4*)(Z + (size_t)(row0 + t) * INWP + ZK + h * 128 + dg);
-            const u32x4 qa = qs[0], qb = qs[1], ka = ks[0], kb = ks[1];
-            const unsigned qw[8] = {qa.x, qa.y, qa.z, qa.w, qb.x, qb.y, qb.z, qb.w}, kw[8] = {ka.x, ka.y, ka.z, ka.w, kb.x, kb.y, kb.z, kb.w};
-            unsigned qo[8], ko[8];
-#pragma unroll
-            for (int i = 0; i < 8; ++i) { const float b0 = L[t * 132 + dg + 2 * i], b1 = L[t * 132 + dg + 2 * i + 1];
-                const float eq0 = __expf(b0) * 0.08838834764831845f, eq1 = __expf(b1) * 0.08838834764831845f, ek0 = __expf(fminf(-b0, 80.f)), ek1 = __expf(fminf(-b1, 80.f));
-                qo[i] = cvt_pk_bf16(bflo(qw[i]) * eq0, bfhi(qw[i]) * eq1); ko[i] = cvt_pk_bf16(bflo(kw[i]) * ek0, bfhi(kw[i]) * ek1); }
-            *(LAS u32x4*)(QT + t * 136 + dg) = (u32x4){qo[0], qo[1], qo[2], qo[3]}; *(LAS u32x4*)(QT + t * 136 + dg + 8) = (u32x4){qo[4], qo[5], qo[6], qo[7]};
-            *(LAS u32x4*)(KT + t * 136 + dg) = (u32x4){ko[0], ko[1], ko[2], ko[3]}; *(LAS u32x4*)(KT + t * 136 + dg + 8) = (u32x4){ko[4], ko[5], ko[6], ko[7]};
+            const LAS bf16_t* RQ = (const LAS bf16_t*)(lds + GL_RQ) + (16 * seg) * 128 + d; const LAS bf16_t* RK = (const LAS bf16_t*)(lds + GL_RK) + (16 * seg) * 128 + d;
+#pragma unroll
+            for (int i = 0; i < 16; ++i) { const int t = 16 * seg + i;
+                QT[t * 136 + d] = f2bf(bf2f(RQ[i * 128]) * (0.08838834764831845f * __expf(p[i])));
+                KT[t * 136 + d] = f2bf(bf2f(RK[i * 128]) * __expf(fminf(-p[i], 80.f))); }
+            if (dir == 0) gla_build_vT(lds, tid);
         }
         __syncthreads();
         {
@@ -673,17 +755,17 @@
         }
         __syncthreads();
     }
-#pragma unroll
-    for (int r = 0; r < 16; ++r) { const int t = 32 * rb + (r & 3) + 8 * (r >> 2) + 4 * hi; L[t * 132 + 32 * cb + r32] = o[r]; }
+    LAS float* OS = (LAS float*)(lds + GL_RQ);
+#pragma unroll
+    for (int r = 0; r < 16; ++r) { const int t = 32 * rb + (r & 3) + 8 * (r >> 2) + 4 * hi; OS[t * 132 + 32 * cb + r32] = o[r]; }
     __syncthreads();
     {
         const int t = tid >> 3, eg = (tid & 7) * 16;
         f32x4 v[4]; float ss = 0.f;
 #pragma unroll
-        for (int q = 0; q < 4; ++q) { v[q] = *(const LAS f32x4*)(L + t * 132 + eg + 4 * q); ss += dot4(v[q]); }
+        for (int q = 0; q < 4; ++q) { v[q] = *(const LAS f32x4*)(OS + t * 132 + eg + 4 * q); ss += dot4(v[q]); }
         ss += __shfl_xor(ss, 1); ss += __shfl_xor(ss, 2); ss += __shfl_xor(ss, 4);
         const float rstd = rsqrtf(ss * (1.0f / 128.0f) + EPS);
-        const u32x4* gs = (const u32x4*)(Z + (size_t)(row0 + t) * INWP + ZG + h * 128 + eg); const u32x4 ga = gs[0], gb = gs[1];
         const unsigned gw[8] = {ga.x, ga.y, ga.z, ga.w, gb.x, gb.y, gb.z, gb.w};
         const float* og = P.onorm_g + layer * 128 + eg;
         unsigned ow[8];
@@ -704,14 +786,24 @@
     LAS float* UB = (LAS float*)lds;
     LAS float* YB = (LAS float*)(lds + 46 * 512 * 4);
     const int c = tid;
-    for (int i = 0; i < 46; ++i) { const int row = r0 - 15 + i; float u = 0.f;
-        if (row >= s0 && row < s1) { const float a = bf2f(Z[(size_t)row * INWP + ZCA + c]), g = bf2f(Z[(size_t)row * INWP + ZCG + c]); u = a * sigmoidf_(g); }
-        UB[i * 512 + c] = u; }
+    u32x4 av[6], gv[6];
+#pragma unroll
+    for (int i = 0; i < 6; ++i) { const int pc = tid + 512 * i, rr = pc >> 6, ch = pc & 63, row = r0 - 15 + rr;
+        const bool ok = (pc < 46 * 64) && row >= s0 && row < s1; const bf16_t* zp = Z + (size_t)(ok ? row : s0) * INWP + ch * 8;
+        av[i] = *(const u32x4*)(zp + ZCA); gv[i] = *(const u32x4*)(zp + ZCG);
+        if (!ok) { av[i] = (u32x4){0u, 0u, 0u, 0u}; } }
     float w[31];
 #pragma unroll
     for (int j = 0; j < 31; ++j) w[j] = P.conf_dw[((size_t)layer * 31 + j) * 512 + c];
     const float bias = P.conf_dw_b[layer * 512 + c];
-    LDS_WAIT();
+#pragma unroll
+    for (int i = 0; i < 6; ++i) { const int pc = tid + 512 * i, rr = pc >> 6, ch = pc & 63;
+        if (pc < 46 * 64) { const unsigned aw[4] = {av[i].x, av[i].y, av[i].z, av[i].w}, gw[4] = {gv[i].x, gv[i].y, gv[i].z, gv[i].w};
+            f32x4 u0, u1;
+            u0[0] = bflo(aw[0]) * sigmoidf_(bflo(gw[0])); u0[1] = bfhi(aw[0]) * sigmoidf_(bfhi(gw[0])); u0[2] = bflo(aw[1]) * sigmoidf_(bflo(gw[1])); u0[3] = bfhi(aw[1]) * sigmoidf_(bfhi(gw[1]));
+            u1[0] = bflo(aw[2]) * sigmoidf_(bflo(gw[2])); u1[1] = bfhi(aw[2]) * sigmoidf_(bfhi(gw[2])); u1[2] = bflo(aw[3]) * sigmoidf_(bflo(gw[3])); u1[3] = bfhi(aw[3]) * sigmoidf_(bfhi(gw[3]));
+            *(LAS f32x4*)(UB + rr * 512 + ch * 8) = u0; *(LAS f32x4*)(UB + rr * 512 + ch * 8 + 4) = u1; } }
+    __syncthreads();
 #pragma unroll
     for (int g8 = 0; g8 < 2; ++g8) {
         float win[38];
@@ -953,8 +1045,10 @@
     KParams kp0 = (KParams)__builtin_amdgcn_kernarg_segment_ptr();
     const int wave0 = __builtin_amdgcn_readfirstlane(threadIdx.x >> 6);
 #define OPQ int tid; asm volatile("v_mbcnt_lo_u32_b32 %0, -1, 0\n\tv_mbcnt_hi_u32_b32 %0, -1, %0" : "=v"(tid)); tid |= wave0 << 6; const int lane = tid & 63, wave = __builtin_amdgcn_readfirstlane(tid >> 6); (void)lane; (void)wave; \
-    KParams kp = kp0; asm volatile("" : "+s"(kp)); Params P; { const __attribute__((address_space(4))) unsigned long long* _q = (const __attribute__((address_space(4))) unsigned long long*)kp; unsigned long long* _d = (unsigned long long*)&P; \
-      _Pragma("unroll") for (int _i = 0; _i < (int)(sizeof(Params) / 8); ++_i) _d[_i] = _q[_i]; } unsigned char* const ws = P.ws; (void)ws;
+    KParams kp = kp0; asm volatile("" : "+s"(kp)); Params P; {   \
+      const GAS float* const __attribute__((address_space(4)))* _q = (const GAS float* const __attribute__((address_space(4)))*)kp; const float** _d = (const float**)&P; \
+      _Pragma("unroll") for (int _i = 0; _i < 28; ++_i) _d[_i] = (const float*)_q[_i]; P.ph_lo = kp->ph_lo; P.ph_hi = kp->ph_hi; } \
+    unsigned char* const ws = P.ws; (void)ws;
     volatile LAS unsigned* MISC = (volatile LAS unsigned*)(lds + LDS_MISC);
     for (int u = threadIdx.x; u < 256; u += 512) ((LAS unsigned*)(lds + LDS_MISC))[u] = 0u;
     __syncthreads();
@@ -972,6 +1066,7 @@
 #define QKVB ((bf16_t*)(ws + WS_QKV))
 #define MIXB ((bf16_t*)(ws + WS_MIX))
 #define UB_ ((bf16_t*)(ws + WS_U))
+#define SLAB ((float*)(ws + WS_GU))
 
     for (int rp = 0; rp < PREP(1); ++rp) { if (PHM(0) && IN(0)) { OPQ phase_p0a(P, lds, tid, lane, wave, G, bid); } if (rp + 1 < PREP(1)) { __syncthreads(); } } SEAM(0);
     if (PHM(1) && IN(1)) { OPQ phase_p0b(P, tid, G, bid); } SEAM(1);
@@ -983,26 +1078,36 @@
 
         for (int rp = 0; rp < PREP(3); ++rp) if (PHM(2) && IN(pb + 0)) { OPQ
             const float* xl = layer == 0 ? P.x : XRES; const float* xc = layer == 0 ? P.ctx : XRES + (size_t)ML * DM;
-            phase_norm(xl, xc, MODL, 1, 0, HB, MT, lane, wave, G, bid); } SEAM(pb + 0);
+            phase_norm(lds, xl, xc, MODL, 1, 0, HB, true, SLAB, layer == 0 ? 0 : 11, MODL - (size_t)3 * 6 * DM + ((size_t)2 * 6 + 5) * DM, XRES + (size_t)ML * DM, tid, lane, wave, G, bid); } SEAM(pb + 0);
         for (int rp = 0; rp < PREP(5); ++rp) if (PHM(3) && IN(pb + 1)) { OPQ
             pg8::Gemm g{HB, (const bf16_t*)(ws + WS_WIN) + (size_t)layer * INWP * DM, MT, INWP, DM, DM, DM}; pg8::StaticOrder S; S.init(MT, INWP, G, bid);
             pg8::EpiIn E{ZB, rp == 0 ? RSTAT : (float*)(ws + WS_OP), ROPE};
             pg8::gemm_phase<pg8::EpiIn, pg8::StaticOrder>(lds, g, S, E, tid);
         } SEAM(pb + 1);
         for (int rp = 0; rp < PREP(2); ++rp) {
-        for (int rq = 0; rq < PREP(8); ++rq) if (IN(pb + 2)) { OPQ
+        for (int rq = 0; rq < PREP(8); ++rq) if (IN(pb + 2)) {
+            { OPQ
             for (int r2 = 0; r2 < PREP(16); ++r2) if (PHM(4)) {
                 pg8::Gemm g{ZB + ZCQ, (const bf16_t*)(ws + WS_WUP) + (size_t)layer * NUP * KUP, MT, NUP, KUP, INWP, KUP}; pg8::StaticOrder S; S.init(MT, NUP, G, bid);
                 pg8::EpiUp E{QKVB, RSTAT, ROPE};
                 pg8::gemm_phase<pg8::EpiUp, pg8::StaticOrder>(lds, g, S, E, tid);
             }
-            constexpr int N_G1 = 2 * 4 * 2 * NCH, N_CF = MT / 16, N_SC = MT / 16;
+            constexpr int N_G1 = 2 * 4 * NCH, N_CF = MT / 16, N_SC = MT / 16;
             const int nup_units = (MT / 256) * (NUP / 256);
             int start = bid - (nup_units % G); if (start < 0) start += G;
-            for (int it = start; it < N_G1 + N_CF + N_SC; it += G) {
-                if (it < N_G1) { for (int r2 = 0; r2 < PREP(11); ++r2) if (PHM(5)) gla_g1_item(lds, P, layer, it, tid, lane, wave); }
-                else if (it < N_G1 + N_CF) { for (int r2 = 0; r2 < PREP(12); ++r2) if (PHM(6)) conf_item(lds, P, layer, it - N_G1, tid, lane, wave); }
-                else { for (int r2 = 0; r2 < PREP(17); ++r2) if (PHM(7)) sconv_item(P, layer, it - N_G1 - N_CF, tid); }
+#define FIRST_OF(base) ((base) + ((((start) - (base)) % G) + G) % G)
+            for (int r2 = 0; r2 < PREP(11); ++r2) if (PHM(5)) for (int it = FIRST_OF(0); it < N_G1; it += G) gla_g1_item(lds, P, layer, it, tid, lane, wave);
+            }
+            { OPQ
+            const int nup_units = (MT / 256) * (NUP / 256); constexpr int N_G1 = 2 * 4 * NCH, N_CF = MT / 16;
+            int start = bid - (nup_units % G); if (start < 0) start += G;
+            for (int r2 = 0; r2 < PREP(12); ++r2) if (PHM(6)) for (int it = FIRST_OF(N_G1); it < N_G1 + N_CF; it += G) conf_item(lds, P, layer, it - N_G1, tid, lane, wave);
+            }
+            { OPQ
+            const int nup_units = (MT / 256) * (NUP / 256); constexpr int N_G1 = 2 * 4 * NCH, N_CF = MT / 16, N_SC = MT / 16;
+            int start = bid - (nup_units % G); if (start < 0) start += G;
+            for (int r2 = 0; r2 < PREP(17); ++r2) if (PHM(7)) for (int it = FIRST_OF(N_G1 + N_CF); it < N_G1 + N_CF + N_SC; it += G) sconv_item(P, layer, it - N_G1 - N_CF, tid);
+#undef FIRST_OF
             }
         } SEAM(pb + 2);
         for (int rq = 0; rq < PREP(9); ++rq) if (IN(pb + 3)) { OPQ
@@ -1025,20 +1130,32 @@
         }
         for (int rp = 0; rp < PREP(6); ++rp) if (PHM(13) && IN(pb + 5)) { OPQ
             const float* xl = layer == 0 ? P.x : XRES; const float* xc = layer == 0 ? P.ctx : XRES + (size_t)ML * DM;
-            pg8::Gemm g{MIXB, (const bf16_t*)(ws + WS_WOUT) + (size_t)layer * DM * DM, mrows, DM, DM, DM, DM}; pg8::StaticOrder S; S.init(mrows, DM, G, bid);
-            pg8::EpiRes E{xl, xc, rp == 0 ? XRES : (float*)(ws + WS_GU), MODL + 2 * DM};
+            pg8::Gemm g{MIXB, (const bf16_t*)(ws + WS_WOUT) + (size_t)layer * DM * DM, ML, DM, DM, DM, DM}; pg8::StaticOrder S; S.init(ML, DM, G, bid);
+            pg8::EpiRes E{xl, xc, rp == 0 ? XRES : (float*)(ws + WS_OP), MODL + 2 * DM};
             pg8::gemm_phase<pg8::EpiRes, pg8::StaticOrder>(lds, g, S, E, tid);
+            if (need_ctx) {
+                pg8::Gemm g2{MIXB + (size_t)ML * DM, (const bf16_t*)(ws + WS_WOUT) + (size_t)layer * DM * DM, MC, DM, 256, DM, DM}; pg8::SplitKOrder S2; S2.init(8, G, bid);
+                pg8::EpiSlab E2{SLAB};
+                pg8::gemm_phase<pg8::EpiSlab, pg8::SplitKOrder>(lds, g2, S2, E2, tid);
+            }
         } SEAM(pb + 5);
-        for (int rp = 0; rp < PREP(3); ++rp) if (PHM(2) && IN(pb + 6)) { OPQ phase_norm(XRES, XRES + (size_t)ML * DM, MODL, 4, 3, HB, mrows, lane, wave, G, bid); } SEAM(pb + 6);
+        for (int rp = 0; rp < PREP(3); ++rp) if (PHM(2) && IN(pb + 6)) { OPQ
+            const float* xc = layer == 0 ? P.ctx : XRES + (size_t)ML * DM;
+            phase_norm(lds, XRES, xc, MODL, 4, 3, HB, need_ctx, SLAB, 8, MODL + ((size_t)2 * 6 + 2) * DM, XRES + (size_t)ML * DM, tid, lane, wave, G, bid); } SEAM(pb + 6);
         for (int rp = 0; rp < PREP(4); ++rp) if (PHM(14) && IN(pb + 7)) { OPQ
             pg8::Gemm g{HB, (const bf16_t*)(ws + WS_W13) + (size_t)layer * 2 * DFF * DM, mrows, 2 * DFF, DM, DM, DM}; pg8::StaticOrder S; S.init(mrows, 2 * DFF, G, bid);
             pg8::EpiSwiglu E{UB_};
             pg8::gemm_phase<pg8::EpiSwiglu, pg8::StaticOrder>(lds, g, S, E, tid);
         } SEAM(pb + 7);
         for (int rp = 0; rp < PREP(7); ++rp) if (PHM(15) && IN(pb + 8)) { OPQ
-            pg8::Gemm g{UB_, (const bf16_t*)(ws + WS_W2) + (size_t)layer * DM * DFF, mrows, DM, DFF, DFF, DFF}; pg8::StaticOrder S; S.init(mrows, DM, G, bid);
-            pg8::EpiRes E{XRES, XRES + (size_t)ML * DM, rp == 0 ? XRES : (float*)(ws + WS_GU), MODL + 5 * DM};
+            pg8::Gemm g{UB_, (const bf16_t*)(ws + WS_W2) + (size_t)layer * DM * DFF, ML, DM, DFF, DFF, DFF}; pg8::StaticOrder S; S.init(ML, DM, G, bid);
+            pg8::EpiRes E{XRES, XRES + (size_t)ML * DM, rp == 0 ? XRES : (float*)(ws + WS_OP), MODL + 5 * DM};
             pg8::gemm_phase<pg8::EpiRes, pg8::StaticOrder>(lds, g, S, E, tid);
+            if (need_ctx) {
+                pg8::Gemm g2{UB_ + (size_t)ML * DFF, (const bf16_t*)(ws + WS_W2) + (size_t)layer * DM * DFF, MC, DM, 512, DFF, DFF}; pg8::SplitKOrder S2; S2.init(11, G, bid);
+                pg8::EpiSlab E2{SLAB};
+                pg8::gemm_phase<pg8::EpiSlab, pg8::SplitKOrder>(lds, g2, S2, E2, tid);
+            }
         } SEAM(pb + 8);
     }
     if (PHM(16) && IN(N_PHASES - 1)) { OPQ phase_final(XRES, P.final_g, P.out, lane, wave, G, bid); }
```

Result: faster. 4.865 ms (-11.2%).
